# Kernel tuning notes

Measured on AMD Instinct MI355X. Metric: run time of the kernel, lower is better.

The kernel has to match this reference:

```python
"""Hybrid decoder layer with parallel head groups (Hymba-style) mixing two causal token mixers.

Each layer: pre-RMSNorm -> ONE combined input projection whose columns are partitioned into
  * head group A: MoBA block-sparse softmax attention (8 heads x 64, QK-norm, T5 relative bias,
    learned top-3 past-block choice + own causal block, gathered keys/values) with a SiLU gate path
  * head group B: gated DeltaNet (4 heads x 128, short causal depthwise conv on q/k/v, L2-normed q/k,
    per-head decay, chunked delta rule) with gated per-head RMSNorm output
Branch outputs are concatenated over head groups -> ONE output projection -> residual add.

Inputs:  x (BATCH, SEQ, D_MODEL) float32 plus learned parameters.
Output:  (BATCH, SEQ, D_MODEL).
"""
import math
import jax, jax.numpy as jnp
from jax import lax

D_MODEL = 1024
BATCH = 4
SEQ = 8192
DEPTH = 1

ATTN_HEADS = 8
ATTN_HEAD_DIM = 64
ATTN_WIDTH = ATTN_HEADS * ATTN_HEAD_DIM
MOBA_BLOCK = 256
MOBA_TOPK = 3
MOBA_Q_BLOCK = 64
REL_BUCKETS = 32
REL_MAX_DISTANCE = 128
DN_HEADS = 4
DN_HEAD_K = 128
DN_HEAD_V = 128
DN_QK_WIDTH = DN_HEADS * DN_HEAD_K
DN_V_WIDTH = DN_HEADS * DN_HEAD_V
DN_CONV_WIDTH = 4
DN_CONV_CH = 2 * DN_QK_WIDTH + DN_V_WIDTH
DN_CHUNK = 64
D_MIX = ATTN_WIDTH + DN_V_WIDTH
IN_COLS = 4 * ATTN_WIDTH + DN_CONV_CH + DN_V_WIDTH + 2 * DN_HEADS
EPS = 1e-6


def rms_norm(x, w):
    xf = x.astype(jnp.float32)
    y = xf * lax.rsqrt(jnp.mean(xf * xf, axis=-1, keepdims=True) + EPS)
    return (y * w.astype(jnp.float32)).astype(x.dtype)


def l2_norm(x):
    xf = x.astype(jnp.float32)
    return xf * lax.rsqrt(jnp.sum(xf * xf, axis=-1, keepdims=True) + EPS)


def t5_bucket(dist):
    """Unidirectional T5 bucket of distance (query_pos - key_pos >= 0)."""
    n = jnp.maximum(dist, 0)
    max_exact = REL_BUCKETS // 2
    nf = jnp.maximum(n, 1).astype(jnp.float32)
    large = max_exact + (jnp.log(nf / max_exact) / math.log(REL_MAX_DISTANCE / max_exact)
                         * (REL_BUCKETS - max_exact)).astype(jnp.int32)
    large = jnp.minimum(large, REL_BUCKETS - 1)
    return jnp.where(n < max_exact, n, large)


def causal_depthwise_conv(u, w):
    k_w, ch = w.shape
    return lax.conv_general_dilated(u, w[:, None, :], window_strides=(1,), padding=[(k_w - 1, 0)],
                                    dimension_numbers=('NWC', 'WIO', 'NWC'), feature_group_count=ch)


def moba_attention(q, k, v, rel_bias):
    """q, k, v: [B, H, S, D] (QK-normed). Each query attends to its own block (causal) plus the
    top-3 fully-past blocks scored by q . mean(k over block); selected blocks are gathered."""
    B, H, S, D = q.shape
    nb = -(-S // MOBA_BLOCK)
    s_pad = nb * MOBA_BLOCK
    padw = ((0, 0), (0, 0), (0, s_pad - S), (0, 0))
    q, k, v = jnp.pad(q, padw), jnp.pad(k, padw), jnp.pad(v, padw)
    k_blocks = k.reshape(B, H, nb, MOBA_BLOCK, D)
    v_blocks = v.reshape(B, H, nb, MOBA_BLOCK, D)
    n_gate = max(nb, MOBA_TOPK)
    k_mean = jnp.mean(k_blocks.astype(jnp.float32), axis=3)
    k_mean = jnp.pad(k_mean, ((0, 0), (0, 0), (0, n_gate - nb), (0, 0)))
    scale = D ** -0.5
    b_ix = jnp.arange(B)[:, None, None, None]
    h_ix = jnp.arange(H)[None, :, None, None]
    blk_ar = jnp.arange(MOBA_BLOCK)
    nqb = s_pad // MOBA_Q_BLOCK
    q_sweep = jnp.moveaxis(q.reshape(B, H, nqb, MOBA_Q_BLOCK, D), 2, 0)

    def one_query_block(args):
        qb, q_blk = args
        q_pos = qb * MOBA_Q_BLOCK + jnp.arange(MOBA_Q_BLOCK)
        own = (qb * MOBA_Q_BLOCK) // MOBA_BLOCK
        gate = jnp.einsum('bhqd,bhnd->bhqn', q_blk.astype(jnp.float32), k_mean)
        gate = jnp.where(jnp.arange(n_gate) < own, gate, -jnp.inf)
        _, idx = lax.top_k(gate, MOBA_TOPK)
        valid = idx < own
        idx = jnp.minimum(idx, nb - 1)
        k_sel = k_blocks[b_ix, h_ix, idx]
        v_sel = v_blocks[b_ix, h_ix, idx]
        s_sel = jnp.einsum('bhqd,bhqsjd->bhqsj', q_blk, k_sel).astype(jnp.float32) * scale
        dist_sel = q_pos[None, None, :, None, None] - (idx[..., None] * MOBA_BLOCK + blk_ar)
        s_sel = s_sel + rel_bias[t5_bucket(dist_sel), h_ix[..., None]]
        s_sel = jnp.where(valid[..., None], s_sel, -jnp.inf)
        k_own = lax.dynamic_index_in_dim(k_blocks, own, axis=2, keepdims=False)
        v_own = lax.dynamic_index_in_dim(v_blocks, own, axis=2, keepdims=False)
        dist_own = q_pos[:, None] - (own * MOBA_BLOCK + blk_ar)[None, :]
        s_own = (jnp.einsum('bhqd,bhjd->bhqj', q_blk, k_own).astype(jnp.float32) * scale
                 + jnp.moveaxis(rel_bias[t5_bucket(dist_own)], -1, 0))
        s_own = jnp.where(dist_own >= 0, s_own, -jnp.inf)
        logits = jnp.concatenate([s_own, s_sel.reshape(B, H, MOBA_Q_BLOCK, MOBA_TOPK * MOBA_BLOCK)], axis=-1)
        p = jax.nn.softmax(logits, axis=-1).astype(v.dtype)
        p_own = p[..., :MOBA_BLOCK]
        p_sel = p[..., MOBA_BLOCK:].reshape(B, H, MOBA_Q_BLOCK, MOBA_TOPK, MOBA_BLOCK)
        return (jnp.einsum('bhqj,bhjd->bhqd', p_own, v_own)
                + jnp.einsum('bhqsj,bhqsjd->bhqd', p_sel, v_sel))

    out = lax.map(one_query_block, (jnp.arange(nqb), q_sweep))
    out = jnp.moveaxis(out, 0, 2).reshape(B, H, s_pad, D)
    return out[:, :, :S]


def gated_delta_rule_chunked(q, k, v, g, beta):
    """S_t = a_t S_{t-1} (I - b_t k_t k_t^T) + b_t k_t v_t^T (state as k->v map), o_t = S_t^T q_t.
    q, k: [B,H,S,DK] L2-normed; v: [B,H,S,DV]; g: [B,H,S] log decay; beta: [B,H,S]. float32."""
    B, H, S, DK = q.shape
    DV = v.shape[-1]
    C = DN_CHUNK
    n = S // C
    q = (q * DK ** -0.5).reshape(B, H, n, C, DK)
    k = k.reshape(B, H, n, C, DK)
    v = v.reshape(B, H, n, C, DV)
    beta = beta.reshape(B, H, n, C)
    g = jnp.cumsum(g.reshape(B, H, n, C), axis=-1)
    incl = jnp.tril(jnp.ones((C, C), dtype=bool))
    strict = jnp.tril(jnp.ones((C, C), dtype=bool), k=-1)
    diff = g[..., :, None] - g[..., None, :]
    decay = jnp.where(incl, jnp.exp(jnp.where(incl, diff, 0.0)), 0.0)
    kb = k * beta[..., None]
    lmat = jnp.where(strict, jnp.einsum('bhnid,bhnjd->bhnij', kb, k) * decay, 0.0)
    amat = lmat + jnp.eye(C, dtype=jnp.float32)
    u = lax.linalg.triangular_solve(amat, v * beta[..., None], left_side=True, lower=True, unit_diagonal=True)
    w = lax.linalg.triangular_solve(amat, kb * jnp.exp(g)[..., None], left_side=True, lower=True, unit_diagonal=True)
    a_intra = jnp.einsum('bhnid,bhnjd->bhnij', q, k) * decay
    q_dec = q * jnp.exp(g)[..., None]
    k_dec = k * jnp.exp(g[..., -1:] - g)[..., None]
    g_last = jnp.exp(g[..., -1])

    def step(state, xs):
        q_i, a_i, w_i, u_i, k_i, gl_i = xs
        v_new = u_i - jnp.einsum('bhcd,bhde->bhce', w_i, state)
        o_i = jnp.einsum('bhcd,bhde->bhce', q_i, state) + jnp.einsum('bhcj,bhje->bhce', a_i, v_new)
        state = state * gl_i[..., None, None] + jnp.einsum('bhcd,bhce->bhde', k_i, v_new)
        return state, o_i

    xs = (jnp.moveaxis(q_dec, 2, 0), jnp.moveaxis(a_intra, 2, 0), jnp.moveaxis(w, 2, 0),
          jnp.moveaxis(u, 2, 0), jnp.moveaxis(k_dec, 2, 0), jnp.moveaxis(g_last, 2, 0))
    _, o = lax.scan(step, jnp.zeros((B, H, DK, DV), jnp.float32), xs)
    return jnp.moveaxis(o, 0, 2).reshape(B, H, S, DV)


def setup_inputs(seed: int = 0) -> dict:
    key = jax.random.key(seed)
    ks = jax.random.split(key, 12)
    f32 = jnp.float32
    x = jax.random.normal(ks[0], (BATCH, SEQ, D_MODEL), f32)
    rel_bias = 0.5 * jax.random.normal(ks[1], (REL_BUCKETS, ATTN_HEADS), f32)
    norm_w = 1.0 + 0.02 * jax.random.normal(ks[2], (DEPTH, D_MODEL), f32)
    w_in = jax.random.normal(ks[3], (DEPTH, D_MODEL, IN_COLS), f32) * D_MODEL ** -0.5
    q_norm_w = 1.0 + 0.02 * jax.random.normal(ks[4], (DEPTH, ATTN_HEAD_DIM), f32)
    k_norm_w = 1.0 + 0.02 * jax.random.normal(ks[5], (DEPTH, ATTN_HEAD_DIM), f32)
    conv_w = jax.random.normal(ks[6], (DEPTH, DN_CONV_WIDTH, DN_CONV_CH), f32) * DN_CONV_WIDTH ** -0.5
    a_log = jnp.log(jax.random.uniform(ks[7], (DEPTH, DN_HEADS), f32, minval=1.0, maxval=16.0))
    dt = jnp.exp(jax.random.uniform(ks[8], (DEPTH, DN_HEADS), f32,
                                    minval=math.log(1e-3), maxval=math.log(1e-1)))
    dt_bias = dt + jnp.log(-jnp.expm1(-dt))
    dn_norm_w = 1.0 + 0.02 * jax.random.normal(ks[9], (DEPTH, DN_HEAD_V), f32)
    w_out = jax.random.normal(ks[10], (DEPTH, D_MIX, D_MODEL), f32) * D_MIX ** -0.5
    return {"x": x, "rel_bias": rel_bias, "norm_w": norm_w, "w_in": w_in,
            "q_norm_w": q_norm_w, "k_norm_w": k_norm_w, "conv_w": conv_w,
            "a_log": a_log, "dt_bias": dt_bias, "dn_norm_w": dn_norm_w, "w_out": w_out}


def reference(x, rel_bias, norm_w, w_in, q_norm_w, k_norm_w, conv_w, a_log, dt_bias, dn_norm_w, w_out):
    B, S, _ = x.shape
    splits = [ATTN_WIDTH, 2 * ATTN_WIDTH, 3 * ATTN_WIDTH, 4 * ATTN_WIDTH,
              4 * ATTN_WIDTH + DN_CONV_CH, 4 * ATTN_WIDTH + DN_CONV_CH + DN_V_WIDTH,
              4 * ATTN_WIDTH + DN_CONV_CH + DN_V_WIDTH + DN_HEADS]
    for layer in range(DEPTH):
        h = rms_norm(x, norm_w[layer])
        proj = jnp.einsum('bsd,dc->bsc', h, w_in[layer])
        q_a, k_a, v_a, z_a, qkv_dn, z_dn, b_dn, a_dn = jnp.split(proj, splits, axis=-1)

        heads_a = lambda t: t.reshape(B, S, ATTN_HEADS, ATTN_HEAD_DIM).transpose(0, 2, 1, 3)
        qa = rms_norm(heads_a(q_a), q_norm_w[layer])
        ka = rms_norm(heads_a(k_a), k_norm_w[layer])
        va = heads_a(v_a)
        o_a = moba_attention(qa, ka, va, rel_bias)
        o_a = o_a.transpose(0, 2, 1, 3).reshape(B, S, ATTN_WIDTH)
        y_a = o_a * jax.nn.silu(z_a)

        qkv_dn = jax.nn.silu(causal_depthwise_conv(qkv_dn, conv_w[layer]))
        q_d, k_d, v_d = jnp.split(qkv_dn, [DN_QK_WIDTH, 2 * DN_QK_WIDTH], axis=-1)
        q_d = l2_norm(q_d.reshape(B, S, DN_HEADS, DN_HEAD_K)).transpose(0, 2, 1, 3)
        k_d = l2_norm(k_d.reshape(B, S, DN_HEADS, DN_HEAD_K)).transpose(0, 2, 1, 3)
        v_d = v_d.reshape(B, S, DN_HEADS, DN_HEAD_V).transpose(0, 2, 1, 3).astype(jnp.float32)
        beta = jax.nn.sigmoid(b_dn.astype(jnp.float32)).transpose(0, 2, 1)
        g = (-jnp.exp(a_log[layer].astype(jnp.float32))
             * jax.nn.softplus(a_dn.astype(jnp.float32) + dt_bias[layer].astype(jnp.float32))).transpose(0, 2, 1)
        o_d = gated_delta_rule_chunked(q_d, k_d, v_d, g, beta)
        o_d = o_d.transpose(0, 2, 1, 3).astype(x.dtype)
        o_d = rms_norm(o_d, dn_norm_w[layer]).reshape(B, S, DN_V_WIDTH)
        y_d = o_d * jax.nn.silu(z_dn)

        y = jnp.concatenate([y_a, y_d], axis=-1)
        x = x + jnp.einsum('bsc,cd->bsd', y, w_out[layer])
    return x
```

## Files before the change

### kernel.hip

```cpp
#include <hip/hip_runtime.h>
#include <stdint.h>
#include <math.h>
#include <cstdio>

typedef unsigned short bf16_t;
typedef short bf16x8 __attribute__((ext_vector_type(8)));
typedef float f32x4 __attribute__((ext_vector_type(4)));
typedef unsigned u32x4 __attribute__((ext_vector_type(4)));

constexpr int NB = 4, SEQ = 8192, DM = 1024, MTOK = NB * SEQ;
constexpr int AH = 8, AD = 64, AW = 512, NBLK = 32;
constexpr int DH = 4, DKH = 128, NCOL = 4104, DCONV = 1536;
constexpr float EPS = 1e-6f;
constexpr float LOG2E = 1.4426950408889634f;
constexpr float QSCALE = 0.125f * LOG2E;

constexpr size_t MiB = 1u << 20;
constexpr size_t WS_CTL = 0, CTL_BYTES = 1 * MiB;
constexpr size_t WS_KMEAN = 512 * 1024;
constexpr size_t WS_WT1 = 1 * MiB;
constexpr size_t WS_WT2 = 9 * MiB;
constexpr size_t WS_BETA = 11 * MiB;
constexpr size_t WS_GDEC = 11 * MiB + 512 * 1024;
constexpr size_t WS_QA = 12 * MiB, WS_KA = 44 * MiB, WS_VA = 76 * MiB;
constexpr size_t WS_ZA = 108 * MiB, WS_ZD = 140 * MiB;
constexpr size_t WS_QKVD = 172 * MiB;
constexpr size_t WS_QD = 268 * MiB, WS_KD = 300 * MiB, WS_VD = 332 * MiB;
constexpr size_t WS_REC = 268 * MiB;
constexpr size_t WS_GLB = 256 * 1024;
constexpr size_t WS_Y = 412 * MiB;
constexpr size_t WS_END = 476 * MiB;
constexpr size_t OUT_OD = 64 * MiB;

__device__ __forceinline__ unsigned short f2bf(float f) { unsigned u = __float_as_uint(f); return (unsigned short)((u + 0x7fffu + ((u >> 16) & 1u)) >> 16); }
__device__ __forceinline__ float bf2f(unsigned short u) { return __uint_as_float(((unsigned)u) << 16); }
__device__ __forceinline__ float wave_sum(float v) {
#pragma unroll
    for (int o = 1; o < 64; o <<= 1) v += __shfl_xor(v, o);
    return v;
}
__device__ __forceinline__ float silu_f(float x) { return x / (1.0f + __expf(-x)); }
__host__ __device__ __forceinline__ int wt1_logical(int p) { const int pn = p >> 8, t = p & 255, bj = t >> 7, wc = (t >> 5) & 3, i = t & 31; return 256 * pn + 64 * wc + 32 * bj + i; }
__host__ __device__ __forceinline__ int wt1_physical(int c) { const int pn = c >> 8, wc = (c >> 6) & 3, bj = (c >> 5) & 1, i = c & 31; return 256 * pn + 128 * bj + 32 * wc + i; }

__device__ __forceinline__ void wt_tile(const float* W, int ldw, bf16_t* WT, int kb, int pb, bool perm, float* lds, int tid) {
#pragma unroll 4
    for (int i = 0; i < 16; ++i) { const int kk = i * 4 + (tid >> 6), pp = tid & 63, p = pb * 64 + pp; const int c = perm ? wt1_logical(p) : p;
        lds[kk * 65 + pp] = W[(size_t)(kb * 64 + kk) * ldw + c]; }
    __syncthreads();
#pragma unroll 4
    for (int i = 0; i < 16; ++i) { const int pp = i * 4 + (tid >> 6), kk = tid & 63;
        WT[(size_t)(pb * 64 + pp) * 1024 + kb * 64 + kk] = f2bf(lds[kk * 65 + pp]); }
    __syncthreads();
}
__global__ void __launch_bounds__(256) k_wt(const float* w_in, const float* w_out, bf16_t* WT1, bf16_t* WT2) {
    __shared__ float lds[64 * 65];
    const int tid = threadIdx.x;
    for (int it = blockIdx.x; it < 1024 + 256; it += gridDim.x) {
        if (it < 1024) wt_tile(w_in, NCOL, WT1, it & 15, it >> 4, true, lds, tid);
        else { const int r = it - 1024; wt_tile(w_out, DM, WT2, r & 15, r >> 4, false, lds, tid); }
    }
}

__global__ void __launch_bounds__(256) k_rows(const float* x, const float* norm_w, const float* w_in, const float* a_log, const float* dt_bias,
                                              bf16_t* HN, float* BETA, float* GDEC) {
    __shared__ float w8[1024 * 8];
    const int tid = threadIdx.x, lane = tid & 63, wave = tid >> 6;
    for (int i = tid; i < 1024 * 8; i += 256) w8[i] = w_in[(size_t)(i >> 3) * NCOL + 4096 + (i & 7)];
    __syncthreads();
    f32x4 nw[4];
#pragma unroll
    for (int j = 0; j < 4; ++j) nw[j] = ((const f32x4*)norm_w)[lane + 64 * j];
    const int gw = blockIdx.x * 4 + wave, ngw = gridDim.x * 4;
    for (int row = gw; row < MTOK; row += ngw) {
        const f32x4* xr = (const f32x4*)(x + (size_t)row * DM) + lane;
        f32x4 v[4]; float ss = 0.f;
#pragma unroll
        for (int j = 0; j < 4; ++j) { v[j] = xr[64 * j]; ss += v[j][0] * v[j][0] + v[j][1] * v[j][1] + v[j][2] * v[j][2] + v[j][3] * v[j][3]; }
        ss = wave_sum(ss);
        const float rstd = 1.0f / sqrtf(ss * (1.0f / DM) + EPS);
        float d[8];
#pragma unroll
        for (int c = 0; c < 8; ++c) d[c] = 0.f;
#pragma unroll
        for (int j = 0; j < 4; ++j) {
            f32x4 h = v[j] * rstd * nw[j];
            unsigned lo = (unsigned)f2bf(h[0]) | ((unsigned)f2bf(h[1]) << 16), hi = (unsigned)f2bf(h[2]) | ((unsigned)f2bf(h[3]) << 16);
            *(uint2*)(HN + (size_t)row * DM + 4 * (lane + 64 * j)) = make_uint2(lo, hi);
#pragma unroll
            for (int e = 0; e < 4; ++e) { const float* wr = w8 + (4 * (lane + 64 * j) + e) * 8;
#pragma unroll
                for (int c = 0; c < 8; ++c) d[c] += h[e] * wr[c]; }
        }
#pragma unroll
        for (int c = 0; c < 8; ++c) d[c] = wave_sum(d[c]);
        if (lane < 4) {
            const int hh = lane; float bd = d[0], ad = d[4];
            if (hh == 1) { bd = d[1]; ad = d[5]; } else if (hh == 2) { bd = d[2]; ad = d[6]; } else if (hh == 3) { bd = d[3]; ad = d[7]; }
            const float beta = 1.0f / (1.0f + expf(-bd));
            const float z = ad + dt_bias[hh];
            const float sp = fmaxf(z, 0.f) + log1pf(expf(-fabsf(z)));
            const float g = -expf(a_log[hh]) * sp;
            const int b = row / SEQ, s = row % SEQ;
            BETA[(size_t)(b * DH + hh) * SEQ + s] = beta; GDEC[(size_t)(b * DH + hh) * SEQ + s] = g;
        }
    }
}

struct G1Out { bf16_t *QA, *KA, *VA, *ZA, *ZD, *QKVD; float* KMEAN; const float *qnw, *knw; };
__global__ void __launch_bounds__(256) k_gemm1(const bf16_t* HN, const bf16_t* WT1, G1Out o) {
    const int tid = threadIdx.x, lane = tid & 63, wave = tid >> 6, fr = lane & 15, fq = lane >> 4;
    const int rt = blockIdx.x >> 4, gq = blockIdx.x & 15, cg = gq * 4 + wave;
    f32x4 acc[2][4];
#pragma unroll
    for (int m = 0; m < 2; ++m)
#pragma unroll
        for (int n = 0; n < 4; ++n) acc[m][n] = (f32x4){0.f, 0.f, 0.f, 0.f};
    const bf16_t* ap[2]; const bf16_t* bp[4];
#pragma unroll
    for (int m = 0; m < 2; ++m) ap[m] = HN + (size_t)(rt * 32 + m * 16 + fr) * DM + 8 * fq;
#pragma unroll
    for (int n = 0; n < 4; ++n) bp[n] = WT1 + (size_t)wt1_physical(cg * 64 + n * 16 + fr) * DM + 8 * fq;
    for (int k0 = 0; k0 < DM; k0 += 32) {
        bf16x8 a[2], b[4];
#pragma unroll
        for (int m = 0; m < 2; ++m) a[m] = *(const bf16x8*)(ap[m] + k0);
#pragma unroll
        for (int n = 0; n < 4; ++n) b[n] = *(const bf16x8*)(bp[n] + k0);
#pragma unroll
        for (int m = 0; m < 2; ++m)
#pragma unroll
            for (int n = 0; n < 4; ++n) acc[m][n] = __builtin_amdgcn_mfma_f32_16x16x32_bf16(a[m], b[n], acc[m][n], 0, 0, 0);
    }
    const int row_base = rt * 32, b_ = row_base / SEQ;
    if (cg < 16) {
        const bool isq = cg < 8; const int head = cg & 7; const float* nwp = isq ? o.qnw : o.knw;
        float nwv[4];
#pragma unroll
        for (int n = 0; n < 4; ++n) nwv[n] = nwp[n * 16 + fr];
        float ksum[4] = {0.f, 0.f, 0.f, 0.f};
#pragma unroll
        for (int m = 0; m < 2; ++m)
#pragma unroll
            for (int r = 0; r < 4; ++r) {
                float ss = 0.f;
#pragma unroll
                for (int n = 0; n < 4; ++n) ss += acc[m][n][r] * acc[m][n][r];
                ss += __shfl_xor(ss, 1); ss += __shfl_xor(ss, 2); ss += __shfl_xor(ss, 4); ss += __shfl_xor(ss, 8);
                const float rs = 1.0f / sqrtf(ss * (1.0f / 64.0f) + EPS);
                const int row = row_base + m * 16 + fq * 4 + r, s = row % SEQ;
                bf16_t* dst = (isq ? o.QA : o.KA) + ((size_t)(b_ * AH + head) * SEQ + s) * AD;
#pragma unroll
                for (int n = 0; n < 4; ++n) { const float val = acc[m][n][r] * rs * nwv[n]; ksum[n] += val; dst[n * 16 + fr] = f2bf(isq ? val * QSCALE : val); }
            }
        if (!isq) {
            const int blk = (row_base % SEQ) >> 8;
#pragma unroll
            for (int n = 0; n < 4; ++n) { float t = ksum[n]; t += __shfl_xor(t, 16); t += __shfl_xor(t, 32);
                if (fq == 0) atomicAdd(o.KMEAN + ((size_t)(b_ * AH + head) * NBLK + blk) * AD + n * 16 + fr, t * (1.0f / 256.0f)); }
        }
    } else {
#pragma unroll
        for (int m = 0; m < 2; ++m)
#pragma unroll
            for (int r = 0; r < 4; ++r) {
                const int row = row_base + m * 16 + fq * 4 + r, s = row % SEQ;
#pragma unroll
                for (int n = 0; n < 4; ++n) {
                    const int c = cg * 64 + n * 16 + fr; const float val = acc[m][n][r];
                    if (c < 1536) { const int head = (c - 1024) >> 6; o.VA[((size_t)(b_ * AH + head) * SEQ + s) * AD + (c & 63)] = f2bf(val); }
                    else if (c < 2048) o.ZA[(size_t)row * AW + (c - 1536)] = f2bf(silu_f(val));
                    else if (c < 3584) o.QKVD[(size_t)row * DCONV + (c - 2048)] = f2bf(val);
                    else o.ZD[(size_t)row * AW + (c - 3584)] = f2bf(silu_f(val));
                }
            }
    }
}

__global__ void __launch_bounds__(256) k_gemm2(const bf16_t* Y, const bf16_t* WT2, const float* x, float* out) {
    const int tid = threadIdx.x, lane = tid & 63, wave = tid >> 6, fr = lane & 15, fq = lane >> 4;
    const int rt = blockIdx.x >> 2, gq = blockIdx.x & 3, cg = gq * 4 + wave;
    f32x4 acc[2][4];
#pragma unroll
    for (int m = 0; m < 2; ++m)
#pragma unroll
        for (int n = 0; n < 4; ++n) acc[m][n] = (f32x4){0.f, 0.f, 0.f, 0.f};
    const bf16_t* ap[2]; const bf16_t* bp[4];
#pragma unroll
    for (int m = 0; m < 2; ++m) ap[m] = Y + (size_t)(rt * 32 + m * 16 + fr) * DM + 8 * fq;
#pragma unroll
    for (int n = 0; n < 4; ++n) bp[n] = WT2 + (size_t)(cg * 64 + n * 16 + fr) * DM + 8 * fq;
    for (int k0 = 0; k0 < DM; k0 += 32) {
        bf16x8 a[2], b[4];
#pragma unroll
        for (int m = 0; m < 2; ++m) a[m] = *(const bf16x8*)(ap[m] + k0);
#pragma unroll
        for (int n = 0; n < 4; ++n) b[n] = *(const bf16x8*)(bp[n] + k0);
#pragma unroll
        for (int m = 0; m < 2; ++m)
#pragma unroll
            for (int n = 0; n < 4; ++n) acc[m][n] = __builtin_amdgcn_mfma_f32_16x16x32_bf16(a[m], b[n], acc[m][n], 0, 0, 0);
    }
#pragma unroll
    for (int m = 0; m < 2; ++m)
#pragma unroll
        for (int r = 0; r < 4; ++r) {
            const size_t row = rt * 32 + m * 16 + fq * 4 + r;
#pragma unroll
            for (int n = 0; n < 4; ++n) { const size_t idx = row * DM + cg * 64 + n * 16 + fr; out[idx] = x[idx] + acc[m][n][r]; }
        }
}

__global__ void __launch_bounds__(256) k_dn_prep(const bf16_t* QKVD, const float* conv_w, bf16_t* QD, bf16_t* KD, bf16_t* VD) {
    const int tid = threadIdx.x, lane = tid & 63, wave = tid >> 6;
    const int gw = blockIdx.x * 4 + wave, ngw = gridDim.x * 4;
    for (int it = gw; it < MTOK * DH; it += ngw) {
        const int row = it >> 2, hh = it & 3, b = row / SEQ, s = row % SEQ;
        float val[3][2];
#pragma unroll
        for (int part = 0; part < 3; ++part)
#pragma unroll
            for (int e = 0; e < 2; ++e) {
                const int cc = part * 512 + hh * 128 + lane + 64 * e; float a = 0.f;
#pragma unroll
                for (int j = 0; j < 4; ++j) { const int sj = s - 3 + j; if (sj >= 0) a += conv_w[j * DCONV + cc] * bf2f(QKVD[(size_t)(row - 3 + j) * DCONV + cc]); }
                val[part][e] = silu_f(a);
            }
        float sq = wave_sum(val[0][0] * val[0][0] + val[0][1] * val[0][1]);
        float sk = wave_sum(val[1][0] * val[1][0] + val[1][1] * val[1][1]);
        const float rq = (1.0f / sqrtf(sq + EPS)) * 0.08838834764831845f, rk = 1.0f / sqrtf(sk + EPS);
        const size_t base = ((size_t)(b * DH + hh) * SEQ + s) * DKH;
#pragma unroll
        for (int e = 0; e < 2; ++e) { QD[base + lane + 64 * e] = f2bf(val[0][e] * rq); KD[base + lane + 64 * e] = f2bf(val[1][e] * rk); VD[base + lane + 64 * e] = f2bf(val[2][e]); }
    }
}
__global__ void __launch_bounds__(128) k_dn_seq(const bf16_t* QD, const bf16_t* KD, const bf16_t* VD, const float* BETA, const float* GDEC, float* OD) {
    __shared__ __attribute__((aligned(16))) float kq[2][256];
    const int e = threadIdx.x, bh = blockIdx.x, b = bh >> 2, hh = bh & 3;
    float S[128];
#pragma unroll
    for (int d = 0; d < 128; ++d) S[d] = 0.f;
    const size_t base = (size_t)bh * SEQ * DKH;
    float kn = bf2f(KD[base + e]), qn = bf2f(QD[base + e]), vn_ = bf2f(VD[base + e]), gn = GDEC[(size_t)bh * SEQ], bn = BETA[(size_t)bh * SEQ];
    for (int t = 0; t < SEQ; ++t) {
        float* buf = kq[t & 1];
        buf[e] = kn; buf[128 + e] = qn;
        const float vt = vn_, alpha = __expf(gn), beta = bn;
        if (t + 1 < SEQ) { const size_t nx = base + (size_t)(t + 1) * DKH + e; kn = bf2f(KD[nx]); qn = bf2f(QD[nx]); vn_ = bf2f(VD[nx]); gn = GDEC[(size_t)bh * SEQ + t + 1]; bn = BETA[(size_t)bh * SEQ + t + 1]; }
        __syncthreads();
        float ks = 0.f;
#pragma unroll
        for (int d = 0; d < 128; d += 4) { const f32x4 k4 = *(const f32x4*)(buf + d); ks += k4[0] * S[d] + k4[1] * S[d + 1] + k4[2] * S[d + 2] + k4[3] * S[d + 3]; }
        const float vnew = beta * (vt - alpha * ks);
        float o = 0.f;
#pragma unroll
        for (int d = 0; d < 128; d += 4) { const f32x4 k4 = *(const f32x4*)(buf + d), q4 = *(const f32x4*)(buf + 128 + d);
#pragma unroll
            for (int i = 0; i < 4; ++i) { S[d + i] = alpha * S[d + i] + k4[i] * vnew; o += q4[i] * S[d + i]; } }
        OD[((size_t)b * SEQ + t) * AW + hh * 128 + e] = o;
    }
}

__device__ __forceinline__ int t5_bucket_dev(int n) {
    if (n < 16) return n;
    int bkt = 16;
    bkt += (n >= 19) + (n >= 21) + (n >= 24) + (n >= 27) + (n >= 31) + (n >= 35) + (n >= 40) + (n >= 46) + (n >= 52) + (n >= 59) + (n >= 67) + (n >= 77) + (n >= 87) + (n >= 99) + (n >= 113);
    return bkt;
}
__global__ void __launch_bounds__(256) k_attn(const bf16_t* QA, const bf16_t* KA, const bf16_t* VA, const float* KMEAN, const float* rel_bias,
                                              const float* qnw, const float* knw, const bf16_t* ZA, bf16_t* Y) {
    __shared__ float qs_all[4][64];
    __shared__ float bias_all[4][32];
    const int tid = threadIdx.x, lane = tid & 63, wave = tid >> 6;
    float* qs = qs_all[wave]; float* bt = bias_all[wave];
    const int gq = blockIdx.x * 4 + wave;
    const int bh = gq / SEQ, s = gq % SEQ, h = bh & 7, b = bh >> 3, own = s >> 8;
    float mq = fabsf(qnw[lane]), mk = fabsf(knw[lane]), mb = (lane < 32) ? rel_bias[lane * AH + h] : -1e30f;
#pragma unroll
    for (int o = 1; o < 64; o <<= 1) { mq = fmaxf(mq, __shfl_xor(mq, o)); mk = fmaxf(mk, __shfl_xor(mk, o)); mb = fmaxf(mb, __shfl_xor(mb, o)); }
    const float mref = (8.0f * mq * mk + mb) * LOG2E;
    qs[lane] = bf2f(QA[(size_t)gq * AD + lane]);
    if (lane < 32) bt[lane] = rel_bias[lane * AH + h] * LOG2E;
    __syncthreads();
    float gate = -INFINITY;
    if (lane < own) { const float* km = KMEAN + ((size_t)bh * NBLK + lane) * AD; float a = 0.f;
        for (int d = 0; d < 64; ++d) a += qs[d] * km[d];
        gate = a; }
    unsigned selmask = 0u;
    for (int r = 0; r < 3; ++r) {
        float bv = gate; int bi = lane;
#pragma unroll
        for (int o = 1; o < 64; o <<= 1) { const float ov = __shfl_xor(bv, o); const int oi = __shfl_xor(bi, o); if (ov > bv || (ov == bv && oi < bi)) { bv = ov; bi = oi; } }
        if (bv > -INFINITY) { selmask |= 1u << bi; if (lane == bi) gate = -INFINITY; }
    }
    selmask |= 1u << own;
    float l = 0.f, oacc = 0.f;
    const bf16_t* Kb = KA + (size_t)bh * SEQ * AD; const bf16_t* Vb = VA + (size_t)bh * SEQ * AD;
    for (int j = 0; j <= own; ++j) {
        if (!((selmask >> j) & 1u)) continue;
        for (int t4 = 0; t4 < 4; ++t4) {
            const int kpos = j * 256 + t4 * 64 + lane;
            const bf16_t* kr = Kb + (size_t)kpos * AD; float sc = 0.f;
#pragma unroll
            for (int c = 0; c < 8; ++c) { const bf16x8 kv = *(const bf16x8*)(kr + c * 8);
#pragma unroll
                for (int i = 0; i < 8; ++i) sc += qs[c * 8 + i] * bf2f((unsigned short)kv[i]); }
            const int dist = s - kpos; float p = 0.f;
            if (dist >= 0) p = exp2f(sc + bt[t5_bucket_dev(dist)] - mref);
            l += p;
            const bf16_t* vr = Vb + (size_t)(j * 256 + t4 * 64) * AD + lane;
#pragma unroll 8
            for (int k = 0; k < 64; ++k) oacc += __shfl(p, k) * bf2f(vr[(size_t)k * AD]);
        }
    }
    l = wave_sum(l);
    const size_t tok = (size_t)b * SEQ + s;
    const float yv = (oacc / l) * bf2f(ZA[tok * AW + h * 64 + lane]);
    Y[tok * DM + h * 64 + lane] = f2bf(yv);
}

__global__ void __launch_bounds__(256) k_ycomb(const float* OD, const float* dnw, const bf16_t* ZD, bf16_t* Y) {
    const int tid = threadIdx.x, lane = tid & 63, wave = tid >> 6;
    const int gw = blockIdx.x * 4 + wave, ngw = gridDim.x * 4;
    for (int it = gw; it < MTOK * DH; it += ngw) {
        const int row = it >> 2, hh = it & 3;
        const float a0 = OD[(size_t)row * AW + hh * 128 + lane], a1 = OD[(size_t)row * AW + hh * 128 + 64 + lane];
        const float ss = wave_sum(a0 * a0 + a1 * a1);
        const float rs = 1.0f / sqrtf(ss * (1.0f / 128.0f) + EPS);
        Y[(size_t)row * DM + 512 + hh * 128 + lane] = f2bf(a0 * rs * dnw[lane] * bf2f(ZD[(size_t)row * AW + hh * 128 + lane]));
        Y[(size_t)row * DM + 512 + hh * 128 + 64 + lane] = f2bf(a1 * rs * dnw[64 + lane] * bf2f(ZD[(size_t)row * AW + hh * 128 + 64 + lane]));
    }
}

namespace pg8 {
#define PG8_LAS __attribute__((address_space(3)))
constexpr int BM = 256, BK = 64, HALF = 128, HTB = HALF * BK * 2  , STAGE_BYTES = 8 * HTB, NXCD = 8, WGM = 8;

__host__ __device__ __forceinline__ int lds_byte(int r, int c) { const int st = (r >> 4) * 2 + (c >> 5), rr = r & 15, cc = c & 31, ob = rr * 64 + cc * 2; return st * 1024 + (ob ^ (((ob >> 9) & 1) << 5)); }
__host__ __device__ __forceinline__ void stage_rc(int b, int& R, int& C) { const int st = b / 1024, sb = b % 1024, swz = sb ^ (((sb >> 9) & 1) << 5); R = (st >> 1) * 16 + swz / 64; C = (st & 1) * 32 + (swz % 64) / 2; }
__host__ __device__ __forceinline__ int perm32(int rho) { const int n = rho >> 4, i = rho & 15; return 8 * (i >> 2) + 4 * n + (i & 3); }

struct Unit { int pm, pn; };
struct Gemm { const bf16_t* A; const bf16_t* Bt; int M, N, K; };

struct StaticOrder {
    int nM, nN, nwg, G, c;
    __host__ __device__ void init(int M, int N, int G_, int c_) { nM = M / BM; nN = N / BM; nwg = nM * nN; G = G_; c = c_; }
    __host__ __device__ bool next(int i, Unit& u) const {
        const long L = (long)i * G + c; if (L >= nwg) return false;
        int wgid = (int)L; { const int q = nwg / NXCD, r = nwg % NXCD, xcd = wgid % NXCD, off = wgid / NXCD; wgid = (xcd < r ? xcd * (q + 1) : r * (q + 1) + (xcd - r) * q) + off; }
        const int nig = WGM * nN, gid = wgid / nig, fm = gid * WGM, gsz = (nM - fm) < WGM ? (nM - fm) : WGM;
        u.pm = fm + ((wgid % nig) % gsz); u.pn = (wgid % nig) / gsz; return true;
    }
    __device__ __forceinline__ void a_ready(const Unit&) const {}
    __device__ __forceinline__ void done(const Unit&) const {}
};

__device__ __forceinline__ unsigned cvt_pk_bf16(float lo, float hi) { unsigned r; asm volatile("v_cvt_pk_bf16_f32 %0, %1, %2" : "=v"(r) : "v"(lo), "v"(hi)); return r; }
typedef float f32x2 __attribute__((ext_vector_type(2)));
template <class Epi, class Sched, bool ALIGN_EPI = false, bool SP2 = false>
__device__ __forceinline__ void gemm_phase(PG8_LAS unsigned char* lds, const Gemm g, const Sched& S, const Epi& E) {
    const int tid = threadIdx.x, wid = __builtin_amdgcn_readfirstlane(tid >> 6), lane = tid & 63, wr = wid >> 2, wc = wid & 3, fr = lane & 15, fq = lane >> 4;
    const int K = g.K, nt = K / BK;
    unsigned voffA[2], voffB[2];
#pragma unroll
    for (int i = 0; i < 2; ++i) { int R, C; stage_rc(tid * 16 + i * 8192, R, C); const int Rb = Epi::PERM ? ((R & ~31) + perm32(R & 31)) : R;
        voffA[i] = (unsigned)(R * K + C) * 2u; voffB[i] = (unsigned)(Rb * K + C) * 2u; }
    const size_t kstep = (size_t)(BK * 2);
    const size_t hstep = (size_t)HALF * K * 2;
    const size_t tstep = 2 * hstep;
    const unsigned ldsw = (unsigned)wid * 1024u;
    const int aoff = lds_byte(wr * 64 + fr, fq * 8), boff = lds_byte(wc * 32 + fr, fq * 8);
#define PG8_SA(b, h) (((b) * 2 + (h)) * HTB)
#define PG8_SB(b, h) ((4 + (b) * 2 + (h)) * HTB)
#define PG8_STAGE(bufoff, gbase, voff) do { _Pragma("unroll") for (int _i = 0; _i < 2; ++_i) \
        __builtin_amdgcn_global_load_lds((const unsigned*)((const char*)(gbase) + (voff)[_i]), (PG8_LAS unsigned*)(lds + (bufoff) + ldsw + _i * 8192), 16, 0, 0); } while (0)
#define PG8_LDA(dst, b, h) do { _Pragma("unroll") for (int m = 0; m < 4; ++m) _Pragma("unroll") for (int k = 0; k < 2; ++k) dst[m][k] = *(const PG8_LAS bf16x8*)(lds + PG8_SA(b, h) + aoff + m * 2048 + k * 1024); } while (0)
#define PG8_LDB(dst, b, h) do { _Pragma("unroll") for (int n = 0; n < 2; ++n) _Pragma("unroll") for (int k = 0; k < 2; ++k) dst[n][k] = *(const PG8_LAS bf16x8*)(lds + PG8_SB(b, h) + boff + n * 2048 + k * 1024); } while (0)
#define PG8_MMA(ai, bj, At, Bt) do { __builtin_amdgcn_s_setprio(1); _Pragma("unroll") for (int m = 0; m < 4; ++m) _Pragma("unroll") for (int n = 0; n < 2; ++n) _Pragma("unroll") for (int k = 0; k < 2; ++k) \
        acc[ai][bj][m][n] = __builtin_amdgcn_mfma_f32_16x16x32_bf16(Bt[n][k], At[m][k], acc[ai][bj][m][n], 0, 0, 0); __builtin_amdgcn_s_setprio(0); } while (0)
#define PG8_WAIT_V(n) asm volatile("s_waitcnt vmcnt(" #n ")" ::: "memory")
#define PG8_WAIT_L(n) asm volatile("s_waitcnt lgkmcnt(" #n ")" ::: "memory")
#define PG8_BAR __builtin_amdgcn_s_barrier()
#define PG8_SCHED __builtin_amdgcn_sched_barrier(0)
    Unit cur, nxt; int ui = 0;
    if (!S.next(0, cur)) return;
    f32x4 acc[2][2][4][2];
#pragma unroll
    for (int a = 0; a < 2; ++a)
#pragma unroll
        for (int b = 0; b < 2; ++b)
#pragma unroll
            for (int m = 0; m < 4; ++m)
#pragma unroll
                for (int n = 0; n < 2; ++n) acc[a][b][m][n] = (f32x4){0.f, 0.f, 0.f, 0.f};
    bf16x8 At[4][2], B0[2][2], B1[2][2];
    const char* cA = (const char*)g.A + (size_t)cur.pm * tstep; const char* cB = (const char*)g.Bt + (size_t)cur.pn * tstep;
    S.a_ready(cur);
    if constexpr (SP2) {
        PG8_STAGE(PG8_SB(0, 0), cB, voffB); PG8_STAGE(PG8_SB(0, 1), cB + hstep, voffB); PG8_STAGE(PG8_SA(0, 0), cA, voffA); PG8_STAGE(PG8_SA(0, 1), cA + hstep, voffA);
        if (wr == 1) PG8_BAR;
        PG8_WAIT_V(2); PG8_BAR;
        PG8_STAGE(PG8_SB(1, 0), cB + kstep, voffB); PG8_STAGE(PG8_SA(1, 0), cA + kstep, voffA); PG8_STAGE(PG8_SB(1, 1), cB + hstep + kstep, voffB);
        PG8_WAIT_V(6); PG8_BAR;
    } else {
        PG8_STAGE(PG8_SB(0, 0), cB, voffB); PG8_STAGE(PG8_SA(0, 0), cA, voffA); PG8_STAGE(PG8_SB(0, 1), cB + hstep, voffB); PG8_STAGE(PG8_SA(0, 1), cA + hstep, voffA);
        if (wr == 1) PG8_BAR;
        PG8_WAIT_V(4); PG8_BAR;
        PG8_STAGE(PG8_SB(1, 0), cB + kstep, voffB); PG8_STAGE(PG8_SA(1, 0), cA + kstep, voffA); PG8_STAGE(PG8_SB(1, 1), cB + hstep + kstep, voffB);
        PG8_WAIT_V(6); PG8_BAR;
    }
    for (;;) {
        const bool has_next = S.next(ui + 1, nxt);
        const char* nA = has_next ? (const char*)g.A + (size_t)nxt.pm * tstep : cA; const char* nB = has_next ? (const char*)g.Bt + (size_t)nxt.pn * tstep : cB;
        for (int t = 0; t < nt; t += 2) {
            const bool last = (t == nt - 2);
            const char* a1 = cA + (size_t)(t + 1) * kstep;
            const char* a2 = last ? nA : cA + (size_t)(t + 2) * kstep; const char* b2 = last ? nB : cB + (size_t)(t + 2) * kstep;
            const char* a3 = a2 + kstep; const char* b3 = b2 + kstep;
            if (last && has_next) S.a_ready(nxt);
            if constexpr (SP2) {
            PG8_LDB(B0, 0, 0); PG8_LDB(B1, 0, 1); PG8_SCHED; PG8_LDA(At, 0, 0); PG8_STAGE(PG8_SA(1, 1), a1 + hstep, voffA);
            PG8_WAIT_V(8); PG8_WAIT_L(0); PG8_BAR; PG8_MMA(0, 0, At, B0); PG8_MMA(0, 1, At, B1); PG8_BAR; PG8_SCHED;
            PG8_LDA(At, 0, 1); PG8_STAGE(PG8_SB(0, 0), b2, voffB); PG8_STAGE(PG8_SB(0, 1), b2 + hstep, voffB); PG8_STAGE(PG8_SA(0, 0), a2, voffA);
            PG8_WAIT_V(8); PG8_WAIT_L(0); PG8_BAR; PG8_MMA(1, 0, At, B0); PG8_MMA(1, 1, At, B1); PG8_BAR; PG8_SCHED;
            PG8_LDB(B0, 1, 0); PG8_LDB(B1, 1, 1); PG8_SCHED; PG8_LDA(At, 1, 0); PG8_STAGE(PG8_SA(0, 1), a2 + hstep, voffA);
            PG8_WAIT_V(8); PG8_WAIT_L(0); PG8_BAR; PG8_MMA(0, 0, At, B0); PG8_MMA(0, 1, At, B1); PG8_BAR; PG8_SCHED;
            PG8_LDA(At, 1, 1); PG8_STAGE(PG8_SB(1, 0), b3, voffB); PG8_STAGE(PG8_SB(1, 1), b3 + hstep, voffB); PG8_STAGE(PG8_SA(1, 0), a3, voffA);
            PG8_WAIT_V(8); PG8_WAIT_L(0); PG8_BAR; PG8_MMA(1, 0, At, B0); PG8_MMA(1, 1, At, B1); PG8_BAR; PG8_SCHED;
            } else {
            PG8_LDB(B0, 0, 0); PG8_SCHED; PG8_LDA(At, 0, 0); PG8_STAGE(PG8_SA(1, 1), a1 + hstep, voffA);
            PG8_WAIT_L(8); PG8_BAR; PG8_WAIT_L(0); PG8_MMA(0, 0, At, B0); PG8_BAR; PG8_SCHED;
            PG8_LDB(B1, 0, 1); PG8_STAGE(PG8_SB(0, 0), b2, voffB);
            PG8_BAR; PG8_WAIT_L(0); PG8_MMA(0, 1, At, B1); PG8_BAR;
            PG8_LDA(At, 0, 1); PG8_STAGE(PG8_SA(0, 0), a2, voffA);
            PG8_BAR; PG8_WAIT_L(0); PG8_MMA(1, 0, At, B0); PG8_BAR; PG8_SCHED;
            PG8_STAGE(PG8_SB(0, 1), b2 + hstep, voffB);
            PG8_WAIT_V(6); PG8_BAR; PG8_MMA(1, 1, At, B1); PG8_BAR;
            PG8_LDB(B0, 1, 0); PG8_SCHED; PG8_LDA(At, 1, 0); PG8_STAGE(PG8_SA(0, 1), a2 + hstep, voffA);
            PG8_WAIT_L(8); PG8_BAR; PG8_WAIT_L(0); PG8_MMA(0, 0, At, B0); PG8_BAR; PG8_SCHED;
            PG8_LDB(B1, 1, 1); PG8_STAGE(PG8_SB(1, 0), b3, voffB);
            PG8_BAR; PG8_WAIT_L(0); PG8_MMA(0, 1, At, B1); PG8_BAR;
            PG8_LDA(At, 1, 1); PG8_STAGE(PG8_SA(1, 0), a3, voffA);
            PG8_BAR; PG8_WAIT_L(0); PG8_MMA(1, 0, At, B0); PG8_BAR; PG8_SCHED;
            PG8_STAGE(PG8_SB(1, 1), b3 + hstep, voffB);
            PG8_WAIT_V(6); PG8_BAR; PG8_MMA(1, 1, At, B1); PG8_BAR;
            }
        }
        if constexpr (ALIGN_EPI) { if (wr == 0) PG8_BAR; }
        if constexpr (!Epi::AFTER_DRAIN) { E(acc, cur, wr, wc, fr, fq); S.done(cur); }
        if (!has_next) break;
#pragma unroll
        for (int a = 0; a < 2; ++a)
#pragma unroll
            for (int b = 0; b < 2; ++b)
#pragma unroll
                for (int m = 0; m < 4; ++m)
#pragma unroll
                    for (int n = 0; n < 2; ++n) acc[a][b][m][n] = (f32x4){0.f, 0.f, 0.f, 0.f};
        cur = nxt; cA = nA; cB = nB; ++ui;
        if constexpr (ALIGN_EPI) { if (wr == 1) PG8_BAR; }
    }
    PG8_WAIT_V(0);
    if constexpr (!ALIGN_EPI) { if (wr == 0) PG8_BAR; }
    PG8_BAR;
    if constexpr (Epi::AFTER_DRAIN) { E.fused(acc, cur, wr, wc, fr, fq, lds, wid, lane); S.done(cur); }
#undef PG8_SA
#undef PG8_SB
#undef PG8_STAGE
#undef PG8_LDA
#undef PG8_LDB
#undef PG8_MMA
#undef PG8_WAIT_V
#undef PG8_WAIT_L
#undef PG8_BAR
#undef PG8_SCHED
}
}

namespace pg8 {
__device__ __forceinline__ float fast_silu(float x) { return x * __builtin_amdgcn_rcpf(1.0f + __expf(-x)); }
struct EpiProj {
    static constexpr bool PERM = true, AFTER_DRAIN = false;
    bf16_t *QA, *KA, *VA, *ZA, *ZD, *QKVD; float* KMEAN; const float *qnw, *knw;
    __device__ __forceinline__ void operator()(const f32x4 (&acc)[2][2][4][2], const Unit& u, int wr, int wc, int fr, int fq) const {
        const int pn = u.pn, b = u.pm >> 5, blk = u.pm & 31;
        const int s0 = blk * 256 + wr * 64 + fr;
        const int row0 = u.pm * BM + wr * 64 + fr;
        if (pn < 4) {
            const bool isq = pn < 2; const int head = (pn & 1) * 4 + wc; const float* nwp = isq ? qnw : knw;
            f32x4 nw[2][2];
#pragma unroll
            for (int bj = 0; bj < 2; ++bj)
#pragma unroll
                for (int n = 0; n < 2; ++n) nw[bj][n] = *(const f32x4*)(nwp + 32 * bj + 8 * fq + 4 * n);
            f32x4 ksum[2][2];
#pragma unroll
            for (int bj = 0; bj < 2; ++bj)
#pragma unroll
                for (int n = 0; n < 2; ++n) ksum[bj][n] = (f32x4){0.f, 0.f, 0.f, 0.f};
            bf16_t* dbase = (isq ? QA : KA) + ((size_t)(b * 8 + head) * 8192) * 64 + 8 * fq;
            const float sc = isq ? 0.125f * 1.4426950408889634f : 1.0f;
#pragma unroll
            for (int ai = 0; ai < 2; ++ai)
#pragma unroll
                for (int m = 0; m < 4; ++m) {
                    float ss = 0.f;
#pragma unroll
                    for (int bj = 0; bj < 2; ++bj)
#pragma unroll
                        for (int n = 0; n < 2; ++n) { const f32x4 v = acc[ai][bj][m][n]; ss += (v[0] * v[0] + v[1] * v[1]) + (v[2] * v[2] + v[3] * v[3]); }
                    ss += __shfl_xor(ss, 16); ss += __shfl_xor(ss, 32);
                    const float rs = (1.0f / sqrtf(ss * (1.0f / 64.0f) + 1e-6f));
                    bf16_t* dst = dbase + (size_t)(s0 + ai * 128 + m * 16) * 64;
#pragma unroll
                    for (int bj = 0; bj < 2; ++bj) {
                        const f32x4 v0 = acc[ai][bj][m][0] * rs * nw[bj][0], v1 = acc[ai][bj][m][1] * rs * nw[bj][1];
                        ksum[bj][0] += v0; ksum[bj][1] += v1;
                        u32x4 w; w.x = cvt_pk_bf16(v0[0] * sc, v0[1] * sc); w.y = cvt_pk_bf16(v0[2] * sc, v0[3] * sc); w.z = cvt_pk_bf16(v1[0] * sc, v1[1] * sc); w.w = cvt_pk_bf16(v1[2] * sc, v1[3] * sc);
                        *(u32x4*)(dst + 32 * bj) = w;
                    }
                }
            if (!isq) {
                float* km = KMEAN + ((size_t)(b * 8 + head) * 32 + blk) * 64 + 8 * fq;
#pragma unroll
                for (int bj = 0; bj < 2; ++bj)
#pragma unroll
                    for (int n = 0; n < 2; ++n)
#pragma unroll
                        for (int e = 0; e < 4; ++e) {
                            float t = ksum[bj][n][e];
                            t += __shfl_xor(t, 1); t += __shfl_xor(t, 2); t += __shfl_xor(t, 4); t += __shfl_xor(t, 8);
                            if (fr == 0) atomicAdd(km + 32 * bj + 4 * n + e, t * (1.0f / 256.0f));
                        }
            }
        } else {
            bf16_t* dbase; size_t ld; int colb; bool act;
            if (pn < 6) { const int head = (pn - 4) * 4 + wc; dbase = VA + ((size_t)(b * 8 + head) * 8192 + blk * 256) * 64; ld = 64; colb = 0; act = false; }
            else if (pn < 8) { dbase = ZA + (size_t)(u.pm * BM) * 512; ld = 512; colb = (pn - 6) * 256 + wc * 64; act = true; }
            else if (pn < 14) { dbase = QKVD + (size_t)(u.pm * BM) * 1536; ld = 1536; colb = (pn - 8) * 256 + wc * 64; act = false; }
            else { dbase = ZD + (size_t)(u.pm * BM) * 512; ld = 512; colb = (pn - 14) * 256 + wc * 64; act = true; }
            const int rloc = wr * 64 + fr;
#pragma unroll
            for (int ai = 0; ai < 2; ++ai)
#pragma unroll
                for (int m = 0; m < 4; ++m) {
                    bf16_t* dst = dbase + (size_t)(rloc + ai * 128 + m * 16) * ld + colb + 8 * fq;
#pragma unroll
                    for (int bj = 0; bj < 2; ++bj) {
                        f32x4 v0 = acc[ai][bj][m][0], v1 = acc[ai][bj][m][1];
                        if (act) {
#pragma unroll
                            for (int e = 0; e < 4; ++e) { v0[e] = fast_silu(v0[e]); v1[e] = fast_silu(v1[e]); }
                        }
                        u32x4 w; w.x = cvt_pk_bf16(v0[0], v0[1]); w.y = cvt_pk_bf16(v0[2], v0[3]); w.z = cvt_pk_bf16(v1[0], v1[1]); w.w = cvt_pk_bf16(v1[2], v1[3]);
                        *(u32x4*)(dst + 32 * bj) = w;
                    }
                }
        }
        (void)row0;
    }
};
struct EpiOut {
    static constexpr bool PERM = false, AFTER_DRAIN = false;
    const float* X; float* O;
    __device__ __forceinline__ void operator()(const f32x4 (&acc)[2][2][4][2], const Unit& u, int wr, int wc, int fr, int fq) const {
        const int row0 = u.pm * BM + wr * 64 + fr, col0 = u.pn * BM + wc * 32 + 4 * fq;
#pragma unroll
        for (int ai = 0; ai < 2; ++ai)
#pragma unroll
            for (int m = 0; m < 4; ++m) { const size_t off = (size_t)(row0 + ai * HALF + m * 16) * 1024 + col0;
#pragma unroll
                for (int bj = 0; bj < 2; ++bj)
#pragma unroll
                    for (int n = 0; n < 2; ++n) { const f32x4 xv = *(const f32x4*)(X + off + bj * HALF + n * 16); *(f32x4*)(O + off + bj * HALF + n * 16) = xv + acc[ai][bj][m][n]; } }
    }
};
}

#define LAS __attribute__((address_space(3)))
constexpr int NWAVES = 8;
constexpr int RING_OFF = 0;
constexpr int LDS_BYTES = 163840;
constexpr int LDSCTL_OFF = LDS_BYTES - 1024, MISC_OFF = LDSCTL_OFF + 320;
constexpr int CW_BAR = 4096;

#define XB_TMO      128
#define XB_XCNT(j)  (256  + 64 * (j))
#define XB_XSUB(j)  (1280 + 64 * (j))
#define XB_XGEN(j)  (2304 + 64 * (j))
#define XB_TOP      3328
#define XB_TOPGEN   3392
#define XCD_BAR_WORDS 3456
#define XB_SPIN_CAP (1u << 18)
__device__ __forceinline__ unsigned xb_ld(unsigned* p)              { return __hip_atomic_load(p, __ATOMIC_RELAXED, __HIP_MEMORY_SCOPE_AGENT); }
__device__ __forceinline__ unsigned xb_add(unsigned* p, unsigned v) { return __hip_atomic_fetch_add(p, v, __ATOMIC_RELAXED, __HIP_MEMORY_SCOPE_AGENT); }
__device__ __forceinline__ unsigned xb_xcc_id() { return (unsigned)__builtin_amdgcn_s_getreg((3 << 11) | 20) & 0xFu; }
#define XB_SPIN(cond, bar) do { unsigned _sp = 0; while (cond) { __builtin_amdgcn_s_sleep(1); \
    if ((++_sp & 255u) == 0u) { if (xb_ld(&(bar)[XB_TMO])) break; if (_sp > XB_SPIN_CAP) { atomicAdd(&(bar)[XB_TMO], 1u); break; } } } } while (0)
struct XcdBarrier { unsigned* bar; unsigned x; volatile LAS unsigned* st; };
__device__ __forceinline__ XcdBarrier xcd_barrier_post(unsigned* bar, volatile LAS unsigned* st) {
    XcdBarrier b; b.bar = bar; b.x = xb_xcc_id(); b.st = st;
    if (threadIdx.x == 0) (void)xb_add(&bar[XB_XCNT(b.x)], 1u);
    return b;
}
__device__ __forceinline__ void xcd_barrier_complete(unsigned* bar, unsigned x, unsigned& nloc, unsigned& nx) {
    const unsigned G = gridDim.x * gridDim.y * gridDim.z;
    unsigned sum, cnt, mine, sp = 0u;
    for (;;) {
        sum = 0u; cnt = 0u; mine = 0u;
#pragma unroll
        for (unsigned j = 0; j < 16; ++j) { const unsigned c = xb_ld(&bar[XB_XCNT(j)]); sum += c; cnt += (c > 0u) ? 1u : 0u; mine = (j == x) ? c : mine; }
        if (sum == G) break;
        __builtin_amdgcn_s_sleep(1);
        if ((++sp & 255u) == 0u) { if (xb_ld(&bar[XB_TMO])) break; if (sp > XB_SPIN_CAP) { atomicAdd(&bar[XB_TMO], 1u); break; } }
    }
    nloc = mine > 0u ? mine : 1u; nx = cnt > 0u ? cnt : 1u;
}
__device__ __forceinline__ void xcd_barrier(const XcdBarrier& b) {
    asm volatile("s_waitcnt vmcnt(0)" ::: "memory");
    __syncthreads();
    if (threadIdx.x == 0) {
        unsigned* bar = b.bar;
        __builtin_amdgcn_s_waitcnt(0);
        unsigned nloc = b.st[0], nx = b.st[1];
        if (nloc == 0u) { xcd_barrier_complete(bar, b.x, nloc, nx); b.st[0] = nloc; b.st[1] = nx; }
        const unsigned old = xb_add(&bar[XB_XSUB(b.x)], 1u);
        const unsigned gen = old / nloc;
        if (old + 1u == (gen + 1u) * nloc) {
            __builtin_amdgcn_fence(__ATOMIC_RELEASE, "agent");
            asm volatile("s_waitcnt vmcnt(0)" ::: "memory");
            const unsigned og = xb_add(&bar[XB_TOP], 1u);
            const unsigned tg = og / nx;
            if (og + 1u == (tg + 1u) * nx) xb_add(&bar[XB_TOPGEN], 1u);
            else XB_SPIN(xb_ld(&bar[XB_TOPGEN]) == tg, bar);
            __builtin_amdgcn_fence(__ATOMIC_ACQUIRE, "agent");
            xb_add(&bar[XB_XGEN(b.x)], 1u);
            asm volatile("s_waitcnt vmcnt(0)" ::: "memory");
        } else {
            XB_SPIN(xb_ld(&bar[XB_XGEN(b.x)]) == gen, bar);
            __builtin_amdgcn_fence(__ATOMIC_ACQUIRE, "agent");
            asm volatile("s_waitcnt vmcnt(0)" ::: "memory");
        }
    }
    __syncthreads();
}

struct Ptrs {
    const float *x, *rel_bias, *norm_w, *w_in, *qnw, *knw, *conv_w, *a_log, *dt_bias, *dnw, *w_out;
    float* out; bf16_t* HN; bf16_t *WT1, *WT2; float *BETA, *GDEC, *KMEAN; bf16_t *QA, *KA, *VA, *ZA, *ZD, *QKVD, *QD, *KD, *VD; float* OD; bf16_t* Y; unsigned* ctl; unsigned char* REC; float* GLB;
};
__host__ __device__ inline Ptrs make_ptrs(void* const* d_in, void* d_out, unsigned char* ws) {
    Ptrs p;
    p.x = (const float*)d_in[0]; p.rel_bias = (const float*)d_in[1]; p.norm_w = (const float*)d_in[2]; p.w_in = (const float*)d_in[3]; p.qnw = (const float*)d_in[4]; p.knw = (const float*)d_in[5];
    p.conv_w = (const float*)d_in[6]; p.a_log = (const float*)d_in[7]; p.dt_bias = (const float*)d_in[8]; p.dnw = (const float*)d_in[9]; p.w_out = (const float*)d_in[10];
    p.out = (float*)d_out; p.HN = (bf16_t*)d_out;
    p.WT1 = (bf16_t*)(ws + WS_WT1); p.WT2 = (bf16_t*)(ws + WS_WT2); p.BETA = (float*)(ws + WS_BETA); p.GDEC = (float*)(ws + WS_GDEC); p.KMEAN = (float*)(ws + WS_KMEAN);
    p.QA = (bf16_t*)(ws + WS_QA); p.KA = (bf16_t*)(ws + WS_KA); p.VA = (bf16_t*)(ws + WS_VA); p.ZA = (bf16_t*)(ws + WS_ZA); p.ZD = (bf16_t*)(ws + WS_ZD); p.QKVD = (bf16_t*)(ws + WS_QKVD);
    p.QD = (bf16_t*)(ws + WS_QD); p.KD = (bf16_t*)(ws + WS_KD); p.VD = (bf16_t*)(ws + WS_VD); p.OD = (float*)((unsigned char*)d_out + OUT_OD); p.Y = (bf16_t*)(ws + WS_Y); p.ctl = (unsigned*)(ws + WS_CTL); p.REC = ws + WS_REC; p.GLB = (float*)(ws + WS_GLB);
    return p;
}


namespace dn {
using f32x16=__attribute__((ext_vector_type(16)))float;
typedef unsigned u32x2v __attribute__((ext_vector_type(2)));
constexpr int REC_NW=0, REC_QD=16384, REC_KT=32768, REC_AI=49152, REC_U=57344, REC_BYTES=73728;
constexpr int CH=64;
__device__ __forceinline__ int crow(int r,int hi){return (r&3)+8*(r>>2)+4*hi;}
typedef float f32x2_t __attribute__((ext_vector_type(2))); typedef __bf16 bf16x2_t __attribute__((ext_vector_type(2)));
__device__ __forceinline__ unsigned cvtpk(float lo,float hi){f32x2_t v={lo,hi};bf16x2_t b=__builtin_convertvector(v,bf16x2_t);return __builtin_bit_cast(unsigned,b);}
__device__ __forceinline__ float bflo(unsigned w){return __uint_as_float(w<<16);}
__device__ __forceinline__ float bfhi(unsigned w){return __uint_as_float(w&0xffff0000u);}
#define DN_MFMA32(a,b,c) __builtin_amdgcn_mfma_f32_32x32x16_bf16((a),(b),(c),0,0,0)
#define DN_MFMA4(a,b,c) __builtin_amdgcn_mfma_f32_16x16x4f32((a),(b),(c),0,0,0)
#define DN_BAR() asm volatile("s_waitcnt vmcnt(0) lgkmcnt(0)\n\ts_barrier":::"memory")

constexpr int P_QI=0, P_KI=16384, P_XT=32768, XT_LD=68, P_LF=P_XT+256*XT_LD*4, LF_LD=68, P_DF=P_LF+64*LF_LD*4, DF_LD=20, P_GC=P_DF+4*16*DF_LD*4, P_EG=P_GC+256, P_EKD=P_EG+256, P_BETA=P_EKD+256, P_END=P_BETA+256;
static_assert(P_END<=131072,"prep LDS");

__device__ __forceinline__ void prep_chunk(int c,const bf16_t*QKVD,const float*conv_w,const float*BETA,const float*GDEC,unsigned char*rec,float*GLB,LAS unsigned char*lds){
  const int tid=threadIdx.x; int lane=tid&63; asm volatile("":"+v"(lane));
  const int wid=__builtin_amdgcn_readfirstlane(tid>>6);
  const int bh=c>>7,n=c&127,b=bh>>2,h=bh&3,s0=n*CH; const size_t tok0=(size_t)b*SEQ+s0;
  LAS float*GC=(LAS float*)(lds+P_GC); LAS float*EG=(LAS float*)(lds+P_EG); LAS float*EKD=(LAS float*)(lds+P_EKD); LAS float*BT=(LAS float*)(lds+P_BETA);
  LAS float*XT=(LAS float*)(lds+P_XT); LAS float*LF=(LAS float*)(lds+P_LF); LAS float*DF=(LAS float*)(lds+P_DF);
  if(wid==0){
    float g=GDEC[(size_t)bh*SEQ+s0+lane];
    #pragma unroll
    for(int o=1;o<64;o<<=1){ const float t=__shfl_up(g,o); if(lane>=o)g+=t; }
    const float gl=__shfl(g,63);
    GC[lane]=g; EG[lane]=__expf(g); EKD[lane]=__expf(gl-g); BT[lane]=BETA[(size_t)bh*SEQ+s0+lane];
    if(lane==63)GLB[c]=__expf(g);
  }
  DN_BAR();
  {
    float cw[3][4][2];
    #pragma unroll
    for(int p=0;p<3;++p)
      #pragma unroll
      for(int j=0;j<4;++j){ const float2 w2=*(const float2*)(conv_w+j*DCONV+p*512+h*128+2*lane); cw[p][j][0]=w2.x; cw[p][j][1]=w2.y; }
    unsigned xr[3][11];
    #pragma unroll
    for(int rr=0;rr<11;++rr){ const int sp=s0+8*wid-3+rr;
      #pragma unroll
      for(int p=0;p<3;++p) xr[p][rr]=(sp>=0)?*(const unsigned*)(QKVD+(tok0+8*wid-3+rr)*DCONV+p*512+h*128+2*lane):0u; }
    #pragma unroll
    for(int i=0;i<8;++i){
      const int pos=8*wid+i;
      float v[3][2];
      #pragma unroll
      for(int p=0;p<3;++p){ float a0=0.f,a1=0.f;
        #pragma unroll
        for(int j=0;j<4;++j){ a0+=cw[p][j][0]*bflo(xr[p][i+j]); a1+=cw[p][j][1]*bfhi(xr[p][i+j]); }
        v[p][0]=a0*__builtin_amdgcn_rcpf(1.0f+__expf(-a0)); v[p][1]=a1*__builtin_amdgcn_rcpf(1.0f+__expf(-a1)); }
      const float sq=wave_sum(v[0][0]*v[0][0]+v[0][1]*v[0][1]), sk=wave_sum(v[1][0]*v[1][0]+v[1][1]*v[1][1]);
      const float rq=(1.0f/sqrtf(sq+EPS))*0.08838834764831845f, rk=1.0f/sqrtf(sk+EPS);
      const float q0=v[0][0]*rq,q1=v[0][1]*rq,k0=v[1][0]*rk,k1=v[1][1]*rk;
      const int ch=2*lane; const int off=((ch>>3)*64+pos)*16+(ch&7)*2;
      *(LAS unsigned*)(lds+P_QI+off)=cvtpk(q0,q1);
      *(LAS unsigned*)(lds+P_KI+off)=cvtpk(k0,k1);
      const float bt=BT[pos], be=bt*EG[pos];
      XT[(ch)*XT_LD+pos]=v[2][0]*bt; XT[(ch+1)*XT_LD+pos]=v[2][1]*bt;
      XT[(128+ch)*XT_LD+pos]=k0*be; XT[(128+ch+1)*XT_LD+pos]=k1*be;
    }
  }
  DN_BAR();
  {
    const int r32=lane&31,hi=lane>>5;
    if(wid<6){
      const int kind=wid/3, w3=wid%3;
      const int ta=(kind==0)?(w3==0?0:1):(w3==2?1:0);
      const int tb=(kind==0)?(w3==2?1:0):(w3==0?0:1);
      const LAS unsigned char*Ab=lds+P_KI+(32*ta+r32)*16+hi*1024;
      const LAS unsigned char*Bb=lds+(kind==0?P_KI:P_QI)+(32*tb+r32)*16+hi*1024;
      f32x16 acc=f32x16{};
      #pragma unroll
      for(int ks=0;ks<8;++ks){ const bf16x8 a=*(const LAS bf16x8*)(Ab+ks*2048), bb=*(const LAS bf16x8*)(Bb+ks*2048); acc=DN_MFMA32(a,bb,acc); }
      if(kind==0){
        const int j=32*tb+r32; const float gj=GC[j];
        #pragma unroll
        for(int r=0;r<16;++r){ const int i=32*ta+crow(r,0)+4*hi; const float val=(j<i)?BT[i]*acc[r]*__expf(GC[i]-gj):0.f; LF[i*LF_LD+j]=val; }
      } else {
        const int i=32*tb+r32; const float gi=GC[i];
        float o_[16];
        #pragma unroll
        for(int r=0;r<16;++r){ const int j=32*ta+crow(r,0)+4*hi; o_[r]=(j<=i)?acc[r]*__expf(gi-GC[j]):0.f; }
        #pragma unroll
        for(int s=0;s<2;++s){ u32x4 w; w.x=cvtpk(o_[8*s],o_[8*s+1]); w.y=cvtpk(o_[8*s+2],o_[8*s+3]); w.z=cvtpk(o_[8*s+4],o_[8*s+5]); w.w=cvtpk(o_[8*s+6],o_[8*s+7]);
          *(u32x4*)(rec+REC_AI+((tb*4+2*ta+s)*64+lane)*16)=w; }
      }
    } else {
      if(wid==6){
        #pragma unroll 4
        for(int f=0;f<16;++f){ const int i2=f>>3,ks=f&7,pos=32*i2+r32; const float e=EG[pos];
          const u32x2v lo=*(const LAS u32x2v*)(lds+P_QI+((2*ks)*64+pos)*16+8*hi), hi2=*(const LAS u32x2v*)(lds+P_QI+((2*ks+1)*64+pos)*16+8*hi);
          u32x4 w; w.x=cvtpk(bflo(lo.x)*e,bfhi(lo.x)*e); w.y=cvtpk(bflo(lo.y)*e,bfhi(lo.y)*e); w.z=cvtpk(bflo(hi2.x)*e,bfhi(hi2.x)*e); w.w=cvtpk(bflo(hi2.y)*e,bfhi(hi2.y)*e);
          *(u32x4*)(rec+REC_QD+(f*64+lane)*16)=w; }
      } else {
        #pragma unroll 2
        for(int f=0;f<16;++f){ const int t=f>>2,ks=f&3,dk=32*t+r32; const LAS unsigned short*kp=(const LAS unsigned short*)(lds+P_KI+(dk>>3)*1024+(dk&7)*2);
          float x[8];
          #pragma unroll
          for(int j=0;j<8;++j){ const int pos=16*ks+8*(j>>2)+4*hi+(j&3); x[j]=__uint_as_float(((unsigned)kp[pos*8])<<16)*EKD[pos]; }
          u32x4 w; w.x=cvtpk(x[0],x[1]); w.y=cvtpk(x[2],x[3]); w.z=cvtpk(x[4],x[5]); w.w=cvtpk(x[6],x[7]);
          *(u32x4*)(rec+REC_KT+(f*64+lane)*16)=w; }
      }
    }
  }
  DN_BAR();
  if(wid==0){
    const int bb=lane>>4,j=lane&15; float t[16];
    #pragma unroll
    for(int i=0;i<16;++i){ float s=(i==j)?1.0f:0.0f;
      #pragma unroll
      for(int m=0;m<i;++m) s-=LF[(16*bb+i)*LF_LD+16*bb+m]*t[m];
      t[i]=s; DF[(bb*16+i)*DF_LD+j]=s; }
  }
  DN_BAR();
  {
    const int cl=lane&15,g=lane>>4;
    #pragma unroll 1
    for(int cc=0;cc<2;++cc){
      const int ct=2*wid+cc, col=16*ct+cl;
      f32x4 Y[4];
      #pragma unroll
      for(int bb=0;bb<4;++bb){
        f32x4 acc=*(const LAS f32x4*)(XT+col*XT_LD+16*bb+4*g);
        #pragma unroll
        for(int c2=0;c2<bb;++c2){ const f32x4 La=*(const LAS f32x4*)(LF+(16*bb+cl)*LF_LD+16*c2+4*g);
          #pragma unroll
          for(int r=0;r<4;++r) acc=DN_MFMA4(-La[r],Y[c2][r],acc); }
        const f32x4 Da=*(const LAS f32x4*)(DF+(bb*16+cl)*DF_LD+4*g);
        f32x4 z=(f32x4){0.f,0.f,0.f,0.f};
        #pragma unroll
        for(int r=0;r<4;++r) z=DN_MFMA4(Da[r],acc[r],z);
        Y[bb]=z;
      }
      if(ct<8){
        const int dv=col,c4=dv>>5,r32=dv&31;
        #pragma unroll
        for(int bb=0;bb<4;++bb){ const int i2=bb>>1,rh=bb&1,hi2=g&1;
          const uint2 w=make_uint2(cvtpk(Y[bb][0],Y[bb][1]),cvtpk(Y[bb][2],Y[bb][3]));
          *(uint2*)(rec+REC_U+((((c4*2+i2)*2+rh)*64+hi2*32+r32)*8+4*(g>>1))*2)=w; }
      } else {
        const int kt=ct-8;
        #pragma unroll
        for(int bb=0;bb<4;++bb){
          f32x4 zt=(f32x4){0.f,0.f,0.f,0.f};
          #pragma unroll
          for(int r=0;r<4;++r) zt=DN_MFMA4(Y[bb][r],(cl==4*g+r)?-1.0f:0.0f,zt);
          const int pos=16*bb+cl,i2=pos>>5,r32=pos&31,hi2=g&1;
          const uint2 w=make_uint2(cvtpk(zt[0],zt[1]),cvtpk(zt[2],zt[3]));
          *(uint2*)(rec+REC_NW+(((i2*8+kt)*64+hi2*32+r32)*8+4*(g>>1))*2)=w; }
      }
    }
  }
  DN_BAR();
}

__device__ __forceinline__ void glds16(const void*gsrc,unsigned lds_dst){unsigned keep;
  asm volatile("s_mov_b32 %0, m0\n\ts_mov_b32 m0, %2\n\ts_nop 0\n\tglobal_load_lds_dwordx4 %1, off\n\ts_mov_b32 m0, %0":"=&s"(keep):"v"(gsrc),"s"(lds_dst):"memory");}
__device__ __forceinline__ bf16x8 pack8(const f32x16&x,int s){ u32x4 p; p.x=cvtpk(x[8*s],x[8*s+1]); p.y=cvtpk(x[8*s+2],x[8*s+3]); p.z=cvtpk(x[8*s+4],x[8*s+5]); p.w=cvtpk(x[8*s+6],x[8*s+7]); return __builtin_bit_cast(bf16x8,p); }

__device__ __forceinline__ void scan_head(int bh,const unsigned char*REC,const float*GLB,float*OD,char*shm){
  const int tid=threadIdx.x; int lane=tid&63; asm volatile("":"+v"(lane));
  const int wid=__builtin_amdgcn_readfirstlane(tid>>6);
  const int b=bh>>2,h=bh&3;
  const unsigned lds0=(unsigned)(uintptr_t)shm;
  const LAS unsigned char*ldsb=(const LAS unsigned char*)shm;
  const unsigned char*recb=REC+(size_t)bh*128*REC_BYTES;
  if(wid>=4){
    const int lw=wid-4;
    #define DN_FILL(nn,bufoff) do{ const unsigned char*src_=recb+(size_t)(nn)*REC_BYTES+lane*16; \
      _Pragma("unroll") for(int p=0;p<18;++p) glds16(src_+(lw+4*p)*1024,(unsigned)__builtin_amdgcn_readfirstlane(lds0+(bufoff)+(lw+4*p)*1024)); }while(0)
    DN_FILL(0,0);
    DN_BAR();
    for(int n=0;n<128;++n){
      if(n+1<128){ DN_FILL(n+1,((n+1)&1)*REC_BYTES); }
      DN_BAR();
    }
    #undef DN_FILL
  } else {
    const int c4=wid,r32=lane&31,hi=lane>>5;
    f32x16 S[4];
    #pragma unroll
    for(int t=0;t<4;++t)S[t]=f32x16{};
    float*odp=OD+((size_t)b*SEQ)*AW+h*128+32*c4+r32;
    float gl_next=GLB[bh*128];
    asm volatile("s_waitcnt lgkmcnt(0)\n\ts_barrier":::"memory");
    for(int n=0;n<128;++n){
      const LAS unsigned char*rb=ldsb+(n&1)*REC_BYTES+lane*16;
      const float gl=gl_next; gl_next=GLB[bh*128+((n+1)&127)];
      bf16x8 Sb[4][2];
      #pragma unroll
      for(int t=0;t<4;++t){ Sb[t][0]=pack8(S[t],0); Sb[t][1]=pack8(S[t],1); }
      #pragma unroll
      for(int t=0;t<4;++t)S[t]=S[t]*gl;
      f32x16 av[2],ao[2];
      #pragma unroll
      for(int i2=0;i2<2;++i2){
        #pragma unroll
        for(int rh=0;rh<2;++rh){ const u32x4 u=*(const LAS u32x4*)(rb+REC_U+(((c4*2+i2)*2+rh)*64)*16);
          #pragma unroll
          for(int q=0;q<4;++q){ av[i2][8*rh+2*q]=bflo(u[q]); av[i2][8*rh+2*q+1]=bfhi(u[q]); } }
        ao[i2]=f32x16{};
      }
      #pragma unroll
      for(int i2=0;i2<2;++i2)
        #pragma unroll
        for(int ks=0;ks<8;++ks){ const bf16x8 a=*(const LAS bf16x8*)(rb+REC_NW+(i2*8+ks)*1024); av[i2]=DN_MFMA32(a,Sb[ks>>1][ks&1],av[i2]); }
      #pragma unroll
      for(int i2=0;i2<2;++i2)
        #pragma unroll
        for(int ks=0;ks<8;++ks){ const bf16x8 a=*(const LAS bf16x8*)(rb+REC_QD+(i2*8+ks)*1024); ao[i2]=DN_MFMA32(a,Sb[ks>>1][ks&1],ao[i2]); }
      bf16x8 vb[2][2];
      #pragma unroll
      for(int i2=0;i2<2;++i2){ vb[i2][0]=pack8(av[i2],0); vb[i2][1]=pack8(av[i2],1); }
      #pragma unroll
      for(int i2=0;i2<2;++i2)
        #pragma unroll
        for(int ks=0;ks<4;++ks){ if((ks>>1)<=i2){ const bf16x8 a=*(const LAS bf16x8*)(rb+REC_AI+(i2*4+ks)*1024); ao[i2]=DN_MFMA32(a,vb[ks>>1][ks&1],ao[i2]); } }
      #pragma unroll
      for(int t=0;t<4;++t)
        #pragma unroll
        for(int ks=0;ks<4;++ks){ const bf16x8 a=*(const LAS bf16x8*)(rb+REC_KT+(t*4+ks)*1024); S[t]=DN_MFMA32(a,vb[ks>>1][ks&1],S[t]); }
      float*op=odp+(size_t)(n*CH+4*hi)*AW;
      #pragma unroll
      for(int i2=0;i2<2;++i2)
        #pragma unroll
        for(int r=0;r<16;++r) op[(size_t)(32*i2+crow(r,0))*AW]=ao[i2][r];
      asm volatile("s_waitcnt lgkmcnt(0)\n\ts_barrier":::"memory");
    }
  }
  DN_BAR();
}
#undef DN_MFMA32
#undef DN_MFMA4
#undef DN_BAR
}

namespace moba {
using bf16=unsigned short;
using s16x4=__attribute__((ext_vector_type(4)))short;
using f32x16=__attribute__((ext_vector_type(16)))float;
constexpr int D=64,NW=8,QBLK=32,QB=QBLK*NW,KVBLK=64,PITCH=64;
__device__ __forceinline__ int crow(int r,int hi){return (r&3)+8*(r>>2)+4*hi;}
#define SBAR() __builtin_amdgcn_sched_barrier(0)
constexpr int NSLOT=3, SLOTB=8192;
constexpr int LDS_K=0, LDS_V=NSLOT*SLOTB, LDS_WS=2*NSLOT*SLOTB, LDS_OST=LDS_WS+NW*64*4, LDS_TB=LDS_OST+NW*4096, LDS_UNIT=LDS_TB+512, LDS_BYTES=LDS_UNIT+64;
constexpr float NEGBIG=-1.0e30f;
__device__ __forceinline__ void glds16(const void*gsrc,unsigned lds_dst){unsigned keep;
  asm volatile("s_mov_b32 %0, m0\n\ts_mov_b32 m0, %2\n\ts_nop 0\n\tglobal_load_lds_dwordx4 %1, off\n\ts_mov_b32 m0, %0":"=&s"(keep):"v"(gsrc),"s"(lds_dst):"memory");}
typedef float f32x2_t __attribute__((ext_vector_type(2))); typedef __bf16 bf16x2_t __attribute__((ext_vector_type(2)));
__device__ __forceinline__ unsigned cvtpk_s(float lo,float hi){f32x2_t v={lo,hi};bf16x2_t b=__builtin_convertvector(v,bf16x2_t);return __builtin_bit_cast(unsigned,b);}
#define WAIT_BAR(N) asm volatile("s_waitcnt vmcnt(" #N ") lgkmcnt(0)\n\ts_barrier":::"memory")
__device__ __forceinline__ void qkt(f32x16&p0,f32x16&p1,const char*Kslot,const bf16x8*qr,int r32,int hi){
  const f32x16 negm=f32x16{};
  const char*kb=Kslot+hi*1024+r32*16;
  #pragma unroll
  for(int d0=0;d0<4;++d0){
    const bf16x8 b0=*reinterpret_cast<const bf16x8*>(kb+d0*2048);
    const bf16x8 b1=*reinterpret_cast<const bf16x8*>(kb+d0*2048+512);
    if(d0==0){p0=__builtin_amdgcn_mfma_f32_32x32x16_bf16(b0,qr[0],negm,0,0,0);p1=__builtin_amdgcn_mfma_f32_32x32x16_bf16(b1,qr[0],negm,0,0,0);}
    else{p0=__builtin_amdgcn_mfma_f32_32x32x16_bf16(b0,qr[d0],p0,0,0,0);p1=__builtin_amdgcn_mfma_f32_32x32x16_bf16(b1,qr[d0],p1,0,0,0);}}
}
typedef __attribute__((address_space(3))) const char* lds_cptr;
typedef short v4i16_t __attribute__((ext_vector_type(4)));
__device__ __forceinline__ void kload8(bf16x8*kf,lds_cptr kp){
  kf[0]=*(const __attribute__((address_space(3))) bf16x8*)(kp);      kf[1]=*(const __attribute__((address_space(3))) bf16x8*)(kp+512);
  kf[2]=*(const __attribute__((address_space(3))) bf16x8*)(kp+2048); kf[3]=*(const __attribute__((address_space(3))) bf16x8*)(kp+2560);
  kf[4]=*(const __attribute__((address_space(3))) bf16x8*)(kp+4096); kf[5]=*(const __attribute__((address_space(3))) bf16x8*)(kp+4608);
  kf[6]=*(const __attribute__((address_space(3))) bf16x8*)(kp+6144); kf[7]=*(const __attribute__((address_space(3))) bf16x8*)(kp+6656);
}
__device__ __forceinline__ void kload2(bf16x8*kf,lds_cptr kp,int j){ kf[2*j]=*(const __attribute__((address_space(3))) bf16x8*)(kp+j*2048); kf[2*j+1]=*(const __attribute__((address_space(3))) bf16x8*)(kp+j*2048+512); }
__device__ __forceinline__ s16x4 vtr(lds_cptr p){ return __builtin_bit_cast(s16x4,__builtin_amdgcn_ds_read_tr16_b64_v4i16((__attribute__((address_space(3))) v4i16_t*)p)); }
__device__ __forceinline__ void pv(f32x16*o,int vb,bf16x8 pa0,bf16x8 pa1,bf16x8 pa2,bf16x8 pa3){
  #pragma unroll
  for(int d0=0;d0<2;++d0){s16x4 lo[4],hi[4];
    #pragma unroll
    for(int ks=0;ks<4;++ks){
      asm volatile("ds_read_b64_tr_b16 %0,%1 offset:%c2":"=&v"(lo[ks]):"v"(vb),"i"(d0*4096+ks*1024):"memory");
      asm volatile("ds_read_b64_tr_b16 %0,%1 offset:%c2":"=&v"(hi[ks]):"v"(vb),"i"(d0*4096+ks*1024+512):"memory");}
    asm volatile("s_waitcnt lgkmcnt(0)":::"memory");SBAR();
    #define PK(k) (bf16x8){lo[k][0],lo[k][1],lo[k][2],lo[k][3],hi[k][0],hi[k][1],hi[k][2],hi[k][3]}
    o[d0]=__builtin_amdgcn_mfma_f32_32x32x16_bf16(pa0,PK(0),o[d0],0,0,0);
    o[d0]=__builtin_amdgcn_mfma_f32_32x32x16_bf16(pa1,PK(1),o[d0],0,0,0);
    o[d0]=__builtin_amdgcn_mfma_f32_32x32x16_bf16(pa2,PK(2),o[d0],0,0,0);
    o[d0]=__builtin_amdgcn_mfma_f32_32x32x16_bf16(pa3,PK(3),o[d0],0,0,0);
    #undef PK
  }
}
__device__ __forceinline__ void bandfix(f32x16&p0,f32x16&p1,int t,int qpos,int hi,const float*tb){
  const int kb=64*t+4*hi;
  #pragma unroll
  for(int r=0;r<16;++r){ const int kv=kb+(r&3)+8*(r>>2); const int d0=qpos-kv, d1=d0-32;
    const float b0=tb[d0<0?0:(d0>127?127:d0)], b1=tb[d1<0?0:(d1>127?127:d1)];
    p0[r]=d0<0?NEGBIG:p0[r]+b0; p1[r]=d1<0?NEGBIG:p1[r]+b1; if((r&3)==3)SBAR(); }
}

__device__ __forceinline__ void moba_unit(int bh,int qb,const bf16*QA,const bf16*__restrict__ KA,const bf16*__restrict__ VA,const float*KMEAN,const float*rel_bias,const float*qnw,const float*knw,
                                          const bf16*ZA,bf16*Y,char*shm){
  const int tid=threadIdx.x; int lane=tid&63; asm volatile("":"+v"(lane));
  const int r32=lane&31,hi=lane>>5; const int wid=__builtin_amdgcn_readfirstlane(tid>>6);
  const int b=bh>>3,h=bh&7; const int q0=qb*QB;
  const bf16*Qw=QA+((size_t)bh*SEQ+q0+wid*QBLK)*PITCH;
  const bf16*Kh=KA+(size_t)bh*SEQ*PITCH,*Vh=VA+(size_t)bh*SEQ*PITCH;
  const unsigned lds0=(unsigned)(uintptr_t)shm;
  float*tb=(float*)(shm+LDS_TB);
  const bf16*ksrc=Kh+(long)lane*PITCH+wid*8;
  const bf16*vsrc=Vh+(long)(16*(wid&3)+(lane>>2))*PITCH+(wid>>2)*32+(lane&3)*8;
  const unsigned kdst=lds0+LDS_K+wid*1024, vdst=lds0+LDS_V+wid*1024;
  #define DMA_K(t,slot) glds16(ksrc+(long)(t)*KVBLK*PITCH,(unsigned)__builtin_amdgcn_readfirstlane(kdst+(slot)))
  #define DMA_V(t,slot) glds16(vsrc+(long)(t)*KVBLK*PITCH,(unsigned)__builtin_amdgcn_readfirstlane(vdst+(slot)))
  const int vb0=(int)(lds0+LDS_V)+((lane>>4)&1)*32+(lane&3)*8+(4*hi+((lane&15)>>2))*64;
  const char*Kbase=shm+LDS_K; bf16x8 kf[8];
  const lds_cptr shm3=(lds_cptr)shm; const lds_cptr kp0=shm3+LDS_K+hi*1024+r32*16; const lds_cptr vp0=shm3+LDS_V+((lane>>4)&1)*32+(lane&3)*8+(4*hi+((lane&15)>>2))*64;
  const int NT=(q0+QB)/KVBLK;
  DMA_K(0,0);DMA_V(0,0);DMA_K(1,SLOTB);
  bf16x8 qr[4];
  #pragma unroll
  for(int d0=0;d0<4;++d0)qr[d0]=*reinterpret_cast<const bf16x8*>(&Qw[(long)r32*PITCH+d0*16+hi*8]);
  const float L2E=1.4426950408889634f;
  if(tid<128) tb[tid]=(rel_bias[t5_bucket_dev(tid)*8+h]-rel_bias[31*8+h])*L2E;
  unsigned selmask;
  { f32x16 gt=f32x16{};
    const float*km=KMEAN+((size_t)bh*32+r32)*64+hi*8;
    #pragma unroll
    for(int d0=0;d0<4;++d0){ const f32x4 ka=*(const f32x4*)(km+d0*16), kb_=*(const f32x4*)(km+d0*16+4);
      u32x4 w; w.x=cvtpk_s(ka[0],ka[1]); w.y=cvtpk_s(ka[2],ka[3]); w.z=cvtpk_s(kb_[0],kb_[1]); w.w=cvtpk_s(kb_[2],kb_[3]);
      gt=__builtin_amdgcn_mfma_f32_32x32x16_bf16(__builtin_bit_cast(bf16x8,w),qr[d0],gt,0,0,0); }
    float a1=-INFINITY,a2=-INFINITY,a3=-INFINITY;
    const int qbh=qb-4*hi;
    #pragma unroll
    for(int r=0;r<16;++r){ float x=gt[r]; if(crow(r,0)>=qbh)x=-INFINITY; gt[r]=x;
      const float t_=fminf(a1,x); a1=fmaxf(a1,x); const float u_=fminf(a2,t_); a2=fmaxf(a2,t_); a3=fmaxf(a3,u_); }
    const float b1=__shfl_xor(a1,32),b2=__shfl_xor(a2,32),b3=__shfl_xor(a3,32);
    const float th=fmaxf(fmaxf(a3,b3),fmaxf(fminf(a2,b1),fminf(a1,b2)));
    unsigned m_=0u;
    #pragma unroll
    for(int r=0;r<16;++r){ if(gt[r]>=th&&gt[r]>-INFINITY)m_|=1u<<crow(r,0); }
    m_<<=4*hi;
    selmask=m_|(unsigned)__shfl_xor((int)m_,32);
  }
  float l_reg=0.f;f32x16 o[2];o[0]=f32x16{};o[1]=f32x16{};
  const int qpos=q0+wid*QBLK+r32;
  #define MSK(tt) (((((tt)>>2)==qb)||((selmask>>((tt)>>2))&1u))?0xffffffffu:0u)
  #define BANDFIX(P0,P1,t) do{ if((t)>=NT-6){ bandfix(P0,P1,(t),qpos,hi,tb); } }while(0)
  f32x16 pA0,pA1,pB0,pB1;
  int sl_prev=0,sl_cur=0,sl_next=SLOTB;
  #define ROT() do{sl_prev=sl_cur;sl_cur=sl_next;sl_next=(sl_next==(NSLOT-1)*SLOTB)?0:sl_next+SLOTB;}while(0)
  DMA_K(2,2*SLOTB);
  WAIT_BAR(3);
  qkt(pA0,pA1,Kbase,qr,r32,hi);asm volatile("s_nop 15\n\ts_nop 7":"+v"(pA0),"+v"(pA1));BANDFIX(pA0,pA1,0);
  _Pragma("unroll") for(int r=0;r<16;++r)pA0[r]=__builtin_amdgcn_exp2f(pA0[r]);
  _Pragma("unroll") for(int r=0;r<16;++r)pA1[r]=__builtin_amdgcn_exp2f(pA1[r]);
  WAIT_BAR(0);
  DMA_K(3,0);DMA_V(1,SLOTB);
  ROT();
  kload8(kf,kp0+sl_cur);
  WAIT_BAR(2);
  s16x4 vlo[8],vhi[8]; u32x4 pw0,pw1,pw2,pw3;
  #define PKW(P,B) (cvtpk_s(P[B],P[B+1])&mk_)
  #define PAF(k) __builtin_bit_cast(bf16x8,pw##k)
  #define VFR(i) (bf16x8){vlo[i][0],vlo[i][1],vlo[i][2],vlo[i][3],vhi[i][0],vhi[i][1],vhi[i][2],vhi[i][3]}
  #define PIN(x) asm volatile("":"+v"(x))
  #define GAPA(MF,A0,A1,A2,A3,W0,W1,PW) do{ MF; sacc+=A0; sacc+=A1; sacc+=A2; sacc+=A3; PIN(sacc); W0; W1; PIN(PW); SBAR(); }while(0)
  #define EX(v) __builtin_amdgcn_exp2f(v)
  #define GAPB(MF,X,B) do{ MF; X[B]=EX(X[B]); X[B+1]=EX(X[B+1]); X[B+2]=EX(X[B+2]); X[B+3]=EX(X[B+3]); PIN(X); SBAR(); }while(0)
  #define VRD(i) do{ vlo[i]=vtr(vp_+(((i)>>2)*4096+((i)&3)*1024)); vhi[i]=vtr(vp_+(((i)>>2)*4096+((i)&3)*1024+512)); }while(0)
  #define KRD(G,j) do{ if(G){ kload2(kf,kp0+sl_next,j); SBAR(); } }while(0)
  #define STEP(C0,C1,P0,P1,t,GK,GV,GL) do{ SBAR(); \
    const lds_cptr vp_=vp0+sl_prev; const unsigned mk_=MSK((t)-1); const f32x16 zc_=f32x16{}; \
    VRD(0); SBAR(); float sacc=(P0[0]+P0[1]); \
    GAPA(C0=__builtin_amdgcn_mfma_f32_32x32x16_bf16(kf[0],qr[0],zc_,0,0,0), P0[2],P0[3],P0[4],P0[5],     pw0[0]=PKW(P0,0), pw0[1]=PKW(P0,2), pw0); \
    VRD(4); SBAR(); GAPA(C1=__builtin_amdgcn_mfma_f32_32x32x16_bf16(kf[1],qr[0],zc_,0,0,0), P0[6],P0[7],P0[8],P0[9],     pw0[2]=PKW(P0,4), pw0[3]=PKW(P0,6), pw0); \
    VRD(1); SBAR(); GAPA(C0=__builtin_amdgcn_mfma_f32_32x32x16_bf16(kf[2],qr[1],C0,0,0,0),   P0[10],P0[11],P0[12],P0[13], pw1[0]=PKW(P0,8), pw1[1]=PKW(P0,10), pw1); \
    VRD(5); SBAR(); GAPA(C1=__builtin_amdgcn_mfma_f32_32x32x16_bf16(kf[3],qr[1],C1,0,0,0),   P0[14],P0[15],P1[0],P1[1],   pw1[2]=PKW(P0,12),pw1[3]=PKW(P0,14), pw1); \
    VRD(2); SBAR(); GAPA(C0=__builtin_amdgcn_mfma_f32_32x32x16_bf16(kf[4],qr[2],C0,0,0,0),   P1[2],P1[3],P1[4],P1[5],     pw2[0]=PKW(P1,0), pw2[1]=PKW(P1,2), pw2); \
    VRD(6); SBAR(); GAPA(C1=__builtin_amdgcn_mfma_f32_32x32x16_bf16(kf[5],qr[2],C1,0,0,0),   P1[6],P1[7],P1[8],P1[9],     pw2[2]=PKW(P1,4), pw2[3]=PKW(P1,6), pw2); \
    VRD(3); SBAR(); GAPA(C0=__builtin_amdgcn_mfma_f32_32x32x16_bf16(kf[6],qr[3],C0,0,0,0),   P1[10],P1[11],P1[12],P1[13], pw3[0]=PKW(P1,8), pw3[1]=PKW(P1,10), pw3); \
    VRD(7); SBAR(); GAPA(C1=__builtin_amdgcn_mfma_f32_32x32x16_bf16(kf[7],qr[3],C1,0,0,0),   P1[14],P1[15],0.f,0.f,       pw3[2]=PKW(P1,12),pw3[3]=PKW(P1,14), pw3); \
    l_reg+=__uint_as_float(__float_as_uint(sacc)&mk_); \
    if(GK){DMA_K((t)+3,sl_cur);} if(GV){DMA_V((t)+1,sl_next);} \
    BANDFIX(C0,C1,t); \
    SBAR(); \
    GAPB(o[0]=__builtin_amdgcn_mfma_f32_32x32x16_bf16(PAF(0),VFR(0),o[0],0,0,0), C0,0); \
    GAPB(o[1]=__builtin_amdgcn_mfma_f32_32x32x16_bf16(PAF(0),VFR(4),o[1],0,0,0), C0,4); \
    KRD(GL,0); GAPB(o[0]=__builtin_amdgcn_mfma_f32_32x32x16_bf16(PAF(1),VFR(1),o[0],0,0,0), C0,8); \
    KRD(GL,1); GAPB(o[1]=__builtin_amdgcn_mfma_f32_32x32x16_bf16(PAF(1),VFR(5),o[1],0,0,0), C0,12); \
    KRD(GL,2); GAPB(o[0]=__builtin_amdgcn_mfma_f32_32x32x16_bf16(PAF(2),VFR(2),o[0],0,0,0), C1,0); \
    KRD(GL,3); GAPB(o[1]=__builtin_amdgcn_mfma_f32_32x32x16_bf16(PAF(2),VFR(6),o[1],0,0,0), C1,4); \
    GAPB(o[0]=__builtin_amdgcn_mfma_f32_32x32x16_bf16(PAF(3),VFR(3),o[0],0,0,0), C1,8); \
    GAPB(o[1]=__builtin_amdgcn_mfma_f32_32x32x16_bf16(PAF(3),VFR(7),o[1],0,0,0), C1,12); \
    }while(0)
  int t=1;
  #undef BANDFIX
  #define BANDFIX(P0,P1,t) do{}while(0)
  for(;t+7<NT;t+=2){
    STEP(pB0,pB1,pA0,pA1,t,true,true,true);     WAIT_BAR(2); ROT();
    STEP(pA0,pA1,pB0,pB1,t+1,true,true,true);   WAIT_BAR(2); ROT();
  }
  #undef BANDFIX
  #define BANDFIX(P0,P1,t) do{ if((t)>=NT-6){ bandfix(P0,P1,(t),qpos,hi,tb); } }while(0)
  #define ENDW(tt) do{ if((tt)+3<NT){WAIT_BAR(2);} else if((tt)+2<NT){WAIT_BAR(1);} else {WAIT_BAR(0);} }while(0)
  for(;t+1<NT;t+=2){
    STEP(pB0,pB1,pA0,pA1,t,(t+3<NT),(t+1<NT),(t+1<NT));       ENDW(t);   ROT();
    STEP(pA0,pA1,pB0,pB1,t+1,(t+4<NT),(t+2<NT),(t+2<NT));     ENDW(t+1); ROT();
  }
  STEP(pB0,pB1,pA0,pA1,NT-1,false,false,false);
  { const unsigned mk_=0xffffffffu; float sacc=pB0[0]+pB0[1]; _Pragma("unroll") for(int r=2;r<16;++r)sacc+=pB0[r]; _Pragma("unroll") for(int r=0;r<16;++r)sacc+=pB1[r]; l_reg+=sacc;
    pw0=(u32x4){PKW(pB0,0),PKW(pB0,2),PKW(pB0,4),PKW(pB0,6)};pw1=(u32x4){PKW(pB0,8),PKW(pB0,10),PKW(pB0,12),PKW(pB0,14)};pw2=(u32x4){PKW(pB1,0),PKW(pB1,2),PKW(pB1,4),PKW(pB1,6)};pw3=(u32x4){PKW(pB1,8),PKW(pB1,10),PKW(pB1,12),PKW(pB1,14)};
    SBAR(); pv(o,vb0+sl_cur,PAF(0),PAF(1),PAF(2),PAF(3)); }
  #undef PKW
  #undef PAF
  #undef VFR
  #undef PIN
  #undef GAPA
  #undef GAPB
  #undef EX
  #undef VRD
  #undef KRD
  #undef STEP
  #undef ENDW
  #undef BANDFIX
  #undef MSK
  l_reg+=__shfl_xor(l_reg,32);
  int lane2=threadIdx.x&63; asm volatile("":"+v"(lane2));
  const int r32e=lane2&31,hie=lane2>>5;
  float*wsf=(float*)(shm+LDS_WS)+wid*64;
  if(hie==0)wsf[32+r32e]=l_reg;asm volatile("s_waitcnt lgkmcnt(0)":::"memory");
  float rli[16];
  #pragma unroll
  for(int r=0;r<16;++r)rli[r]=__builtin_amdgcn_rcpf(wsf[32+crow(r,0)+4*hie]);
  { bf16*stg=(bf16*)(shm+LDS_OST)+wid*2048;
    bf16*stgw=stg+(4*hie)*64+r32e;
    #pragma unroll
    for(int r=0;r<16;++r){
      #pragma unroll
      for(int d0=0;d0<2;++d0)stgw[crow(r,0)*64+d0*32]=f2bf(o[d0][r]*rli[r]);}
    asm volatile("s_waitcnt lgkmcnt(0)":::"memory");
    const size_t tok0=(size_t)b*SEQ+q0+wid*QBLK;
    #pragma unroll
    for(int i=0;i<4;++i){const int row=i*8+(lane2>>3),ch=lane2&7; const u32x4 v=*(const u32x4*)(stg+row*64+ch*8);
      const u32x4 z=*(const u32x4*)(ZA+(tok0+row)*512+h*64+ch*8); u32x4 w;
      #pragma unroll
      for(int e=0;e<4;++e){ const float lo_=__uint_as_float(v[e]<<16)*__uint_as_float(z[e]<<16), hi_=__uint_as_float(v[e]&0xffff0000u)*__uint_as_float(z[e]&0xffff0000u); w[e]=cvtpk_s(lo_,hi_); }
      *(u32x4*)(Y+(tok0+row)*1024+h*64+ch*8)=w; } }
  asm volatile("s_waitcnt lgkmcnt(0)\n\ts_barrier":::"memory");
  #undef DMA_K
  #undef DMA_V
  #undef ROT
}
__device__ __forceinline__ void moba_phase(char*lds,const Ptrs&P,unsigned*qctl){
  const int tid=threadIdx.x; volatile unsigned*uw=(volatile unsigned*)(lds+LDS_UNIT);
  const unsigned x0=xb_xcc_id()&7u;
  for(unsigned qi=0;qi<8u;){
    const unsigned x=(x0+qi)&7u;
    if(tid==0){ const unsigned k=__hip_atomic_fetch_add(qctl+64*x,1u,__ATOMIC_RELAXED,__HIP_MEMORY_SCOPE_AGENT); uw[0]=k; }
    asm volatile("s_waitcnt vmcnt(0) lgkmcnt(0)\n\ts_barrier":::"memory");
    const unsigned k=uw[0];
    asm volatile("s_waitcnt lgkmcnt(0)\n\ts_barrier":::"memory");
    if(k>=128u){ ++qi; continue; }
    const int qb=31-(int)(k>>2), bh=(int)x+8*(int)(k&3u);
    moba_unit(bh,qb,P.QA,P.KA,P.VA,P.KMEAN,P.rel_bias,P.qnw,P.knw,P.ZA,P.Y,lds);
  }
}
#undef SBAR
#undef WAIT_BAR
}
constexpr int CW_AQ = 8192;
__device__ __forceinline__ void p0_phase(const Ptrs& P, LAS unsigned char* lds, int tid, int G) {
    const int lane = tid & 63, wave = tid >> 6;
    LAS float* scr = (LAS float*)lds;
    for (int it = blockIdx.x; it < 1024 + 256; it += G) {
        const bool first = it < 1024; const int r = first ? it : it - 1024; const int kb = r & 15, pb = r >> 4;
        const float* W = first ? P.w_in : P.w_out; const int ldw = first ? NCOL : DM; bf16_t* WT = first ? P.WT1 : P.WT2;
#pragma unroll 4
        for (int i = 0; i < 8; ++i) { const int kk = i * 8 + (tid >> 6), pp = tid & 63, p = pb * 64 + pp; const int c = first ? wt1_logical(p) : p;
            scr[kk * 65 + pp] = W[(size_t)(kb * 64 + kk) * ldw + c]; }
        __syncthreads();
#pragma unroll 4
        for (int i = 0; i < 8; ++i) { const int pp = i * 8 + (tid >> 6), kk = tid & 63;
            WT[(size_t)(pb * 64 + pp) * 1024 + kb * 64 + kk] = f2bf(scr[kk * 65 + pp]); }
        __syncthreads();
    }
    LAS float* w8 = (LAS float*)(lds + 32768);
    for (int i = tid; i < 1024 * 8; i += 512) w8[i] = P.w_in[(size_t)(i >> 3) * NCOL + 4096 + (i & 7)];
    __syncthreads();
    f32x4 nw[4];
#pragma unroll
    for (int j = 0; j < 4; ++j) nw[j] = ((const f32x4*)P.norm_w)[lane + 64 * j];
    const int gw = blockIdx.x * NWAVES + wave, ngw = G * NWAVES;
    for (int row = gw; row < MTOK; row += ngw) {
        const f32x4* xr = (const f32x4*)(P.x + (size_t)row * DM) + lane;
        f32x4 v[4]; float ss = 0.f;
#pragma unroll
        for (int j = 0; j < 4; ++j) { v[j] = xr[64 * j]; ss += v[j][0] * v[j][0] + v[j][1] * v[j][1] + v[j][2] * v[j][2] + v[j][3] * v[j][3]; }
        ss = wave_sum(ss);
        const float rstd = 1.0f / sqrtf(ss * (1.0f / DM) + EPS);
        float d[8];
#pragma unroll
        for (int c = 0; c < 8; ++c) d[c] = 0.f;
#pragma unroll
        for (int j = 0; j < 4; ++j) {
            f32x4 h = v[j] * rstd * nw[j];
            unsigned lo = (unsigned)f2bf(h[0]) | ((unsigned)f2bf(h[1]) << 16), hi = (unsigned)f2bf(h[2]) | ((unsigned)f2bf(h[3]) << 16);
            *(uint2*)(P.HN + (size_t)row * DM + 4 * (lane + 64 * j)) = make_uint2(lo, hi);
#pragma unroll
            for (int e = 0; e < 4; ++e) { const LAS f32x4* wr = (const LAS f32x4*)(w8 + (4 * (lane + 64 * j) + e) * 8); const f32x4 wa = wr[0], wb = wr[1];
#pragma unroll
                for (int c = 0; c < 4; ++c) { d[c] += h[e] * wa[c]; d[4 + c] += h[e] * wb[c]; } }
        }
#pragma unroll
        for (int c = 0; c < 8; ++c) d[c] = wave_sum(d[c]);
        if (lane < 4) {
            const int hh = lane; float bd = d[0], ad = d[4];
            if (hh == 1) { bd = d[1]; ad = d[5]; } else if (hh == 2) { bd = d[2]; ad = d[6]; } else if (hh == 3) { bd = d[3]; ad = d[7]; }
            const float beta = 1.0f / (1.0f + expf(-bd));
            const float z = ad + P.dt_bias[hh];
            const float sp = fmaxf(z, 0.f) + log1pf(expf(-fabsf(z)));
            const float g = -expf(P.a_log[hh]) * sp;
            const int b = row / SEQ, s = row % SEQ;
            P.BETA[(size_t)(b * DH + hh) * SEQ + s] = beta; P.GDEC[(size_t)(b * DH + hh) * SEQ + s] = g;
        }
    }
    __syncthreads();
}

struct Args { const float* in[11]; float* out; unsigned char* ws; int ph_lo, ph_hi; };
__global__ void __launch_bounds__(NWAVES * 64, 2) mega(Args args) {
    extern __shared__ __attribute__((aligned(16))) unsigned char lds_raw[];
    LAS unsigned char* lds = (LAS unsigned char*)lds_raw;
    const int tid = threadIdx.x, G = gridDim.x;
    void* din[11];
#pragma unroll
    for (int i = 0; i < 11; ++i) din[i] = (void*)args.in[i];
    const Ptrs P = make_ptrs(din, args.out, args.ws);
    volatile LAS unsigned* MISC = (volatile LAS unsigned*)(lds + MISC_OFF);
    for (int u = tid; u < (LDS_BYTES - LDSCTL_OFF) / 4; u += NWAVES * 64) ((LAS unsigned*)(lds + LDSCTL_OFF))[u] = 0u;
    __syncthreads();
    XcdBarrier bar = xcd_barrier_post(P.ctl + CW_BAR, MISC + 8);
    const int lo = args.ph_lo, hi = args.ph_hi;
#define IN(k) (lo <= (k) && (k) < hi)
#define BOTH(k) (IN(k) && IN((k) + 1))
    if (IN(0)) { p0_phase(P, lds, tid, G); if (BOTH(0)) xcd_barrier(bar); }
    if (IN(1)) {
        pg8::Gemm g{P.HN, P.WT1, MTOK, 4096, DM}; pg8::StaticOrder S; S.init(MTOK, 4096, G, (int)blockIdx.x);
        pg8::EpiProj E{P.QA, P.KA, P.VA, P.ZA, P.ZD, P.QKVD, P.KMEAN, P.qnw, P.knw};
        pg8::gemm_phase<pg8::EpiProj, pg8::StaticOrder, true, true>(lds + RING_OFF, g, S, E);
        if (BOTH(1)) xcd_barrier(bar);
    }
    if (IN(2)) {
        for (int c = blockIdx.x; c < 2048; c += G) dn::prep_chunk(c, P.QKVD, P.conv_w, P.BETA, P.GDEC, P.REC + (size_t)c * dn::REC_BYTES, P.GLB, lds);
        if (BOTH(2)) xcd_barrier(bar);
    }
    if (IN(3)) {
        if (blockIdx.x < 16) dn::scan_head((int)blockIdx.x, P.REC, P.GLB, P.OD, (char*)lds_raw);
        moba::moba_phase((char*)lds_raw, P, P.ctl + CW_AQ);
        if (BOTH(3)) xcd_barrier(bar);
    }
    if (IN(4)) {
        const int lane = tid & 63, wave = tid >> 6;
        const float w0 = P.dnw[lane], w1 = P.dnw[64 + lane];
        for (int it = blockIdx.x * NWAVES + wave; it < MTOK * DH; it += G * NWAVES) {
            const int row = it >> 2, hh = it & 3;
            const float a0 = P.OD[(size_t)row * AW + hh * 128 + lane], a1 = P.OD[(size_t)row * AW + hh * 128 + 64 + lane];
            const float ss = wave_sum(a0 * a0 + a1 * a1);
            const float rs = 1.0f / sqrtf(ss * (1.0f / 128.0f) + EPS);
            P.Y[(size_t)row * DM + 512 + hh * 128 + lane] = f2bf(a0 * rs * w0 * bf2f(P.ZD[(size_t)row * AW + hh * 128 + lane]));
            P.Y[(size_t)row * DM + 512 + hh * 128 + 64 + lane] = f2bf(a1 * rs * w1 * bf2f(P.ZD[(size_t)row * AW + hh * 128 + 64 + lane]));
        }
        if (BOTH(4)) xcd_barrier(bar);
    }
    if (IN(5)) {
        pg8::Gemm g{P.Y, P.WT2, MTOK, DM, DM}; pg8::StaticOrder S; S.init(MTOK, DM, G, (int)blockIdx.x);
        pg8::EpiOut E{P.x, P.out};
        pg8::gemm_phase<pg8::EpiOut, pg8::StaticOrder, true, true>(lds + RING_OFF, g, S, E);
    }
#undef IN
#undef BOTH
}

extern "C" void kernel_launch(void* const* d_in, const int* in_sizes, int n_in, void* d_out, int out_size, void* d_ws, size_t ws_size, hipStream_t stream) {
    static int grid = 0;
    if (grid == 0) {
        if (n_in != 11 || ws_size < WS_END) { fprintf(stderr, "kernel_launch: unexpected inputs / workspace (%d, %zu)\n", n_in, ws_size); grid = -1; return; }
        int dev = 0, cus = 0;
        if (hipGetDevice(&dev) != hipSuccess || hipDeviceGetAttribute(&cus, hipDeviceAttributeMultiprocessorCount, dev) != hipSuccess) { grid = -1; return; }
        if (hipFuncSetAttribute((const void*)mega, hipFuncAttributeMaxDynamicSharedMemorySize, LDS_BYTES) != hipSuccess) { fprintf(stderr, "kernel_launch: hipFuncSetAttribute failed\n"); grid = -1; return; }
        grid = cus;
    }
    if (grid < 0) return;
    unsigned char* ws = (unsigned char*)d_ws;
    const Ptrs P = make_ptrs(d_in, d_out, ws);
    (void)hipMemsetAsync(ws + WS_CTL, 0, CTL_BYTES, stream);
    Args a{};
    for (int i = 0; i < 11; ++i) a.in[i] = (const float*)d_in[i];
    a.out = (float*)d_out; a.ws = ws;
    a.ph_lo = 0; a.ph_hi = 6;
    hipLaunchKernelGGL(mega, dim3(grid), dim3(NWAVES * 64), LDS_BYTES, stream, a);
}
```

Measured before the change: 995.8 us.

## Overlap DeltaNet prep with scan via per-chunk flags and fuse output norm

Merges the DeltaNet prep, chunk scan, output-norm/gate and MoBA phases into one phase. A shared work queue hands out MoBA routing items and prep chunks, and per-chunk ready flags let the scan heads start consuming chunks while prep is still running. This removes two grid-wide barriers. The scan also fuses the gated RMSNorm and Z multiply directly into its epilogue, so it no longer writes and re-reads the fp32 OD buffer. It reworks MoBA into separate routing and KV-unit passes and hand-schedules the scan MFMA sequence. The cost is spin-wait synchronisation, write-through stores, and more complex LDS usage, with a risk of stalls or ordering bugs.

Result: faster. 912.9 us (-8.3%).

```diff
diff --git a/kernel.hip b/kernel.hip
--- a/kernel.hip
+++ b/kernel.hip
@@ -332,6 +332,9 @@
     }
 }
 
+
+#define CBAR_ALL() do{ asm volatile("s_waitcnt vmcnt(0) lgkmcnt(0)":::"memory"); __builtin_amdgcn_s_barrier(); asm volatile("":::"memory"); }while(0)
+#define CBAR_LDS() do{ asm volatile("s_waitcnt lgkmcnt(0)":::"memory"); __builtin_amdgcn_s_barrier(); asm volatile("":::"memory"); }while(0)
 namespace pg8 {
 #define PG8_LAS __attribute__((address_space(3)))
 constexpr int BM = 256, BK = 64, HALF = 128, HTB = HALF * BK * 2  , STAGE_BYTES = 8 * HTB, NXCD = 8, WGM = 8;
@@ -648,7 +651,7 @@
 
 struct Ptrs {
     const float *x, *rel_bias, *norm_w, *w_in, *qnw, *knw, *conv_w, *a_log, *dt_bias, *dnw, *w_out;
-    float* out; bf16_t* HN; bf16_t *WT1, *WT2; float *BETA, *GDEC, *KMEAN; bf16_t *QA, *KA, *VA, *ZA, *ZD, *QKVD, *QD, *KD, *VD; float* OD; bf16_t* Y; unsigned* ctl; unsigned char* REC; float* GLB;
+    float* out; bf16_t* HN; bf16_t *WT1, *WT2; float *BETA, *GDEC, *KMEAN; bf16_t *QA, *KA, *VA, *ZA, *ZD, *QKVD, *QD, *KD, *VD; float* OD; bf16_t* Y; unsigned* ctl; unsigned char* REC; float* GLB; unsigned* SEL; unsigned short* LIST; float* LP; bf16_t* OPART;
 };
 __host__ __device__ inline Ptrs make_ptrs(void* const* d_in, void* d_out, unsigned char* ws) {
     Ptrs p;
@@ -658,6 +661,7 @@
     p.WT1 = (bf16_t*)(ws + WS_WT1); p.WT2 = (bf16_t*)(ws + WS_WT2); p.BETA = (float*)(ws + WS_BETA); p.GDEC = (float*)(ws + WS_GDEC); p.KMEAN = (float*)(ws + WS_KMEAN);
     p.QA = (bf16_t*)(ws + WS_QA); p.KA = (bf16_t*)(ws + WS_KA); p.VA = (bf16_t*)(ws + WS_VA); p.ZA = (bf16_t*)(ws + WS_ZA); p.ZD = (bf16_t*)(ws + WS_ZD); p.QKVD = (bf16_t*)(ws + WS_QKVD);
     p.QD = (bf16_t*)(ws + WS_QD); p.KD = (bf16_t*)(ws + WS_KD); p.VD = (bf16_t*)(ws + WS_VD); p.OD = (float*)((unsigned char*)d_out + OUT_OD); p.Y = (bf16_t*)(ws + WS_Y); p.ctl = (unsigned*)(ws + WS_CTL); p.REC = ws + WS_REC; p.GLB = (float*)(ws + WS_GLB);
+    { unsigned char* o8 = (unsigned char*)d_out; p.SEL = (unsigned*)o8; p.LIST = (unsigned short*)(o8 + 1 * MiB); p.LP = (float*)(o8 + 17 * MiB); p.OPART = (bf16_t*)(o8 + 21 * MiB); }
     return p;
 }
 
@@ -674,12 +678,14 @@
 __device__ __forceinline__ float bfhi(unsigned w){return __uint_as_float(w&0xffff0000u);}
 #define DN_MFMA32(a,b,c) __builtin_amdgcn_mfma_f32_32x32x16_bf16((a),(b),(c),0,0,0)
 #define DN_MFMA4(a,b,c) __builtin_amdgcn_mfma_f32_16x16x4f32((a),(b),(c),0,0,0)
-#define DN_BAR() asm volatile("s_waitcnt vmcnt(0) lgkmcnt(0)\n\ts_barrier":::"memory")
+#define DN_BAR() CBAR_ALL()
+__device__ __forceinline__ void st16_wt(void*p,u32x4 v){ asm volatile("global_store_dwordx4 %0, %1, off sc1\n\ts_nop 1"::"v"(p),"v"(v):"memory"); }
+__device__ __forceinline__ void st8_wt(void*p,unsigned lo,unsigned hi){ __hip_atomic_store((unsigned long long*)p,((unsigned long long)hi<<32)|lo,__ATOMIC_RELAXED,__HIP_MEMORY_SCOPE_AGENT); }
 
 constexpr int P_QI=0, P_KI=16384, P_XT=32768, XT_LD=68, P_LF=P_XT+256*XT_LD*4, LF_LD=68, P_DF=P_LF+64*LF_LD*4, DF_LD=20, P_GC=P_DF+4*16*DF_LD*4, P_EG=P_GC+256, P_EKD=P_EG+256, P_BETA=P_EKD+256, P_END=P_BETA+256;
 static_assert(P_END<=131072,"prep LDS");
 
-__device__ __forceinline__ void prep_chunk(int c,const bf16_t*QKVD,const float*conv_w,const float*BETA,const float*GDEC,unsigned char*rec,float*GLB,LAS unsigned char*lds){
+__device__ __forceinline__ void prep_chunk(int c,const bf16_t*QKVD,const float*conv_w,const float*BETA,const float*GDEC,unsigned char*rec,float*GLB,unsigned*flags,LAS unsigned char*lds){
   const int tid=threadIdx.x; int lane=tid&63; asm volatile("":"+v"(lane));
   const int wid=__builtin_amdgcn_readfirstlane(tid>>6);
   const int bh=c>>7,n=c&127,b=bh>>2,h=bh&3,s0=n*CH; const size_t tok0=(size_t)b*SEQ+s0;
@@ -691,7 +697,7 @@
     for(int o=1;o<64;o<<=1){ const float t=__shfl_up(g,o); if(lane>=o)g+=t; }
     const float gl=__shfl(g,63);
     GC[lane]=g; EG[lane]=__expf(g); EKD[lane]=__expf(gl-g); BT[lane]=BETA[(size_t)bh*SEQ+s0+lane];
-    if(lane==63)GLB[c]=__expf(g);
+    if(lane==63)__hip_atomic_store(GLB+c,__expf(g),__ATOMIC_RELAXED,__HIP_MEMORY_SCOPE_AGENT);
   }
   DN_BAR();
   {
@@ -748,7 +754,7 @@
         for(int r=0;r<16;++r){ const int j=32*ta+crow(r,0)+4*hi; o_[r]=(j<=i)?acc[r]*__expf(gi-GC[j]):0.f; }
         #pragma unroll
         for(int s=0;s<2;++s){ u32x4 w; w.x=cvtpk(o_[8*s],o_[8*s+1]); w.y=cvtpk(o_[8*s+2],o_[8*s+3]); w.z=cvtpk(o_[8*s+4],o_[8*s+5]); w.w=cvtpk(o_[8*s+6],o_[8*s+7]);
-          *(u32x4*)(rec+REC_AI+((tb*4+2*ta+s)*64+lane)*16)=w; }
+          st16_wt(rec+REC_AI+((tb*4+2*ta+s)*64+lane)*16,w); }
       }
     } else {
       if(wid==6){
@@ -756,7 +762,7 @@
         for(int f=0;f<16;++f){ const int i2=f>>3,ks=f&7,pos=32*i2+r32; const float e=EG[pos];
           const u32x2v lo=*(const LAS u32x2v*)(lds+P_QI+((2*ks)*64+pos)*16+8*hi), hi2=*(const LAS u32x2v*)(lds+P_QI+((2*ks+1)*64+pos)*16+8*hi);
           u32x4 w; w.x=cvtpk(bflo(lo.x)*e,bfhi(lo.x)*e); w.y=cvtpk(bflo(lo.y)*e,bfhi(lo.y)*e); w.z=cvtpk(bflo(hi2.x)*e,bfhi(hi2.x)*e); w.w=cvtpk(bflo(hi2.y)*e,bfhi(hi2.y)*e);
-          *(u32x4*)(rec+REC_QD+(f*64+lane)*16)=w; }
+          st16_wt(rec+REC_QD+(f*64+lane)*16,w); }
       } else {
         #pragma unroll 2
         for(int f=0;f<16;++f){ const int t=f>>2,ks=f&3,dk=32*t+r32; const LAS unsigned short*kp=(const LAS unsigned short*)(lds+P_KI+(dk>>3)*1024+(dk&7)*2);
@@ -764,7 +770,7 @@
           #pragma unroll
           for(int j=0;j<8;++j){ const int pos=16*ks+8*(j>>2)+4*hi+(j&3); x[j]=__uint_as_float(((unsigned)kp[pos*8])<<16)*EKD[pos]; }
           u32x4 w; w.x=cvtpk(x[0],x[1]); w.y=cvtpk(x[2],x[3]); w.z=cvtpk(x[4],x[5]); w.w=cvtpk(x[6],x[7]);
-          *(u32x4*)(rec+REC_KT+(f*64+lane)*16)=w; }
+          st16_wt(rec+REC_KT+(f*64+lane)*16,w); }
       }
     }
   }
@@ -801,8 +807,7 @@
         const int dv=col,c4=dv>>5,r32=dv&31;
         #pragma unroll
         for(int bb=0;bb<4;++bb){ const int i2=bb>>1,rh=bb&1,hi2=g&1;
-          const uint2 w=make_uint2(cvtpk(Y[bb][0],Y[bb][1]),cvtpk(Y[bb][2],Y[bb][3]));
-          *(uint2*)(rec+REC_U+((((c4*2+i2)*2+rh)*64+hi2*32+r32)*8+4*(g>>1))*2)=w; }
+          st8_wt(rec+REC_U+((((c4*2+i2)*2+rh)*64+hi2*32+r32)*8+4*(g>>1))*2,cvtpk(Y[bb][0],Y[bb][1]),cvtpk(Y[bb][2],Y[bb][3])); }
       } else {
         const int kt=ct-8;
         #pragma unroll
@@ -811,85 +816,152 @@
           #pragma unroll
           for(int r=0;r<4;++r) zt=DN_MFMA4(Y[bb][r],(cl==4*g+r)?-1.0f:0.0f,zt);
           const int pos=16*bb+cl,i2=pos>>5,r32=pos&31,hi2=g&1;
-          const uint2 w=make_uint2(cvtpk(zt[0],zt[1]),cvtpk(zt[2],zt[3]));
-          *(uint2*)(rec+REC_NW+(((i2*8+kt)*64+hi2*32+r32)*8+4*(g>>1))*2)=w; }
+          st8_wt(rec+REC_NW+(((i2*8+kt)*64+hi2*32+r32)*8+4*(g>>1))*2,cvtpk(zt[0],zt[1]),cvtpk(zt[2],zt[3])); }
       }
     }
   }
   DN_BAR();
+  if(threadIdx.x==0)__hip_atomic_store(flags+c,1u,__ATOMIC_RELAXED,__HIP_MEMORY_SCOPE_AGENT);
+  CBAR_LDS();
 }
 
 __device__ __forceinline__ void glds16(const void*gsrc,unsigned lds_dst){unsigned keep;
   asm volatile("s_mov_b32 %0, m0\n\ts_mov_b32 m0, %2\n\ts_nop 0\n\tglobal_load_lds_dwordx4 %1, off\n\ts_mov_b32 m0, %0":"=&s"(keep):"v"(gsrc),"s"(lds_dst):"memory");}
+__device__ __forceinline__ void glds4(const void*gsrc,unsigned lds_dst){unsigned keep;
+  asm volatile("s_mov_b32 %0, m0\n\ts_mov_b32 m0, %2\n\ts_nop 0\n\tglobal_load_lds_dword %1, off\n\ts_mov_b32 m0, %0":"=&s"(keep):"v"(gsrc),"s"(lds_dst):"memory");}
 __device__ __forceinline__ bf16x8 pack8(const f32x16&x,int s){ u32x4 p; p.x=cvtpk(x[8*s],x[8*s+1]); p.y=cvtpk(x[8*s+2],x[8*s+3]); p.z=cvtpk(x[8*s+4],x[8*s+5]); p.w=cvtpk(x[8*s+6],x[8*s+7]); return __builtin_bit_cast(bf16x8,p); }
 
-__device__ __forceinline__ void scan_head(int bh,const unsigned char*REC,const float*GLB,float*OD,char*shm){
+__device__ __forceinline__ void scan_wait_batch(const unsigned*rdy,int bh,int m0){
+  if((threadIdx.x>>6)==4){
+    const int l_=threadIdx.x&63; unsigned sp=0u;
+    for(;;){ unsigned ok=1u; if(l_<16)ok=__hip_atomic_load(rdy+bh*128+m0+l_,__ATOMIC_RELAXED,__HIP_MEMORY_SCOPE_AGENT);
+      if(__all(ok!=0u))break; __builtin_amdgcn_s_sleep(8); if(++sp>(1u<<17))break; }
+    __builtin_amdgcn_fence(__ATOMIC_ACQUIRE,"agent"); asm volatile("s_waitcnt vmcnt(0)":::"memory");
+  }
+  CBAR_LDS();
+}
+constexpr int SC_RING=2*REC_U, SC_STG=SC_RING, STG_LD=80, SC_SSQ=SC_STG+4*64*STG_LD, SC_DNW=SC_SSQ+2*4*64*4, SC_TCH=SC_DNW+512, SC_END=SC_TCH+1024;
+static_assert(SC_END<=160*1024-1024,"scan LDS");
+__device__ __forceinline__ void scan_head(int bh,const unsigned char*REC,const float*GLB,const float*dnw,const bf16_t*ZD,bf16_t*Y,const unsigned*rdy,char*shm,int flags){
   const int tid=threadIdx.x; int lane=tid&63; asm volatile("":"+v"(lane));
   const int wid=__builtin_amdgcn_readfirstlane(tid>>6);
   const int b=bh>>2,h=bh&3;
   const unsigned lds0=(unsigned)(uintptr_t)shm;
   const LAS unsigned char*ldsb=(const LAS unsigned char*)shm;
   const unsigned char*recb=REC+(size_t)bh*128*REC_BYTES;
+  if(tid<128)((LAS float*)(ldsb+SC_DNW))[tid]=dnw[tid];
+  scan_wait_batch(rdy,bh,0);
   if(wid>=4){
     const int lw=wid-4;
     #define DN_FILL(nn,bufoff) do{ const unsigned char*src_=recb+(size_t)(nn)*REC_BYTES+lane*16; \
-      _Pragma("unroll") for(int p=0;p<18;++p) glds16(src_+(lw+4*p)*1024,(unsigned)__builtin_amdgcn_readfirstlane(lds0+(bufoff)+(lw+4*p)*1024)); }while(0)
-    DN_FILL(0,0);
+      _Pragma("unroll") for(int p=0;p<14;++p) glds16(src_+(lw+4*p)*1024,(unsigned)__builtin_amdgcn_readfirstlane(lds0+(bufoff)+(lw+4*p)*1024)); }while(0)
+    if(!(flags&4)){ DN_FILL(0,0); }
     DN_BAR();
     for(int n=0;n<128;++n){
-      if(n+1<128){ DN_FILL(n+1,((n+1)&1)*REC_BYTES); }
+      if(((n+1)&15)==0&&n+1<128)scan_wait_batch(rdy,bh,n+1);
+      if(n+1<128&&!(flags&4)){ DN_FILL(n+1,((n+1)&1)*REC_U); }
       DN_BAR();
     }
     #undef DN_FILL
+  } else if(flags&8){
+    asm volatile("s_waitcnt lgkmcnt(0)\n\ts_barrier":::"memory");
+    for(int n=0;n<128;++n){ if(((n+1)&15)==0&&n+1<128)scan_wait_batch(rdy,bh,n+1); asm volatile("s_waitcnt lgkmcnt(0)\n\ts_barrier":::"memory"); }
   } else {
     const int c4=wid,r32=lane&31,hi=lane>>5;
     f32x16 S[4];
     #pragma unroll
     for(int t=0;t<4;++t)S[t]=f32x16{};
-    float*odp=OD+((size_t)b*SEQ)*AW+h*128+32*c4+r32;
-    float gl_next=GLB[bh*128];
+    f32x16 ao[2]; ao[0]=f32x16{}; ao[1]=f32x16{};
+    LAS unsigned char*stg=(LAS unsigned char*)(ldsb+SC_STG)+c4*64*STG_LD;
+    LAS float*ssq=(LAS float*)(ldsb+SC_SSQ);
+    const LAS float*dnl=(const LAS float*)(ldsb+SC_DNW)+32*c4+4*hi;
+    const size_t tokb=(size_t)b*SEQ;
+    const int rrow=lane>>2,rch=lane&3;
+    const bf16_t*zdp=ZD+(tokb+rrow)*AW+h*128+32*c4+8*rch; bf16_t*yp=Y+(tokb+rrow)*DM+512+h*128+32*c4+8*rch;
+    const unsigned char*up=recb+REC_U+(size_t)(c4*4)*1024+lane*16;
+    u32x4 un[4],zn[4];
+    #pragma unroll
+    for(int q=0;q<4;++q){ un[q]=*(const u32x4*)(up+q*1024); zn[q]=*(const u32x4*)(zdp+(size_t)(16*q)*AW); }
+    float gl_next=__hip_atomic_load(GLB+bh*128,__ATOMIC_RELAXED,__HIP_MEMORY_SCOPE_AGENT);
     asm volatile("s_waitcnt lgkmcnt(0)\n\ts_barrier":::"memory");
-    for(int n=0;n<128;++n){
-      const LAS unsigned char*rb=ldsb+(n&1)*REC_BYTES+lane*16;
-      const float gl=gl_next; gl_next=GLB[bh*128+((n+1)&127)];
-      bf16x8 Sb[4][2];
+    for(int n=0;n<=128;++n){
+      if(n>0){
+        const LAS float*sq=ssq+((n-1)&1)*256;
+        #pragma unroll
+        for(int i2=0;i2<2;++i2){
+          const int pos=32*i2+r32;
+          const float tot=(sq[pos]+sq[64+pos])+(sq[128+pos]+sq[192+pos]);
+          const float rs=1.0f/sqrtf(tot*(1.0f/128.0f)+EPS);
+          #pragma unroll
+          for(int rq=0;rq<4;++rq){ const f32x4 w4=*(const LAS f32x4*)(dnl+8*rq);
+            const unsigned lo=cvtpk(ao[i2][4*rq]*rs*w4[0],ao[i2][4*rq+1]*rs*w4[1]), hi_=cvtpk(ao[i2][4*rq+2]*rs*w4[2],ao[i2][4*rq+3]*rs*w4[3]);
+            *(LAS u32x2v*)(stg+pos*STG_LD+(8*rq+4*hi)*2)=(u32x2v){lo,hi_}; }
+        }
+        #pragma unroll
+        for(int it=0;it<4;++it){
+          const u32x4 v=*(const LAS u32x4*)(stg+(16*it+rrow)*STG_LD+rch*16); const u32x4 z=zn[it]; u32x4 w;
+          #pragma unroll
+          for(int e=0;e<4;++e) w[e]=cvtpk(bflo(v[e])*bflo(z[e]),bfhi(v[e])*bfhi(z[e]));
+          *(u32x4*)(yp+(size_t)((n-1)*CH+16*it)*DM)=w;
+        }
+      }
+      if(n==128)break;
+      if(((n+1)&15)==0&&n+1<128)scan_wait_batch(rdy,bh,n+1);
+      const LAS unsigned char*rb=ldsb+(n&1)*REC_U+lane*16;
+      const float gl=gl_next; gl_next=__hip_atomic_load(GLB+bh*128+((n+1)&127),__ATOMIC_RELAXED,__HIP_MEMORY_SCOPE_AGENT);
+      f32x16 av[2];
       #pragma unroll
-      for(int t=0;t<4;++t){ Sb[t][0]=pack8(S[t],0); Sb[t][1]=pack8(S[t],1); }
+      for(int i2=0;i2<2;++i2)
+        #pragma unroll
+        for(int rh=0;rh<2;++rh){ const u32x4 u=un[i2*2+rh];
+          #pragma unroll
+          for(int q=0;q<4;++q){ av[i2][8*rh+2*q]=bflo(u[q]); av[i2][8*rh+2*q+1]=bfhi(u[q]); } }
+      { const unsigned char*upn=up+(size_t)((n+1)&127)*REC_BYTES;
+        #pragma unroll
+        for(int q=0;q<4;++q){ un[q]=*(const u32x4*)(upn+q*1024); zn[q]=*(const u32x4*)(zdp+(size_t)(n*CH+16*q)*AW); } }
+      ao[0]=f32x16{}; ao[1]=f32x16{};
+      #define FR(off) (*(const LAS bf16x8*)(rb+(off)))
+      #define LDA(B,ks) do{ B[0]=FR(REC_NW+(ks)*1024); B[1]=FR(REC_QD+(ks)*1024); B[2]=FR(REC_NW+(8+(ks))*1024); B[3]=FR(REC_QD+(8+(ks))*1024); }while(0)
+      #define MMA(B,ks) do{ const bf16x8 sb_=pack8(S[(ks)>>1],(ks)&1); av[0]=DN_MFMA32(B[0],sb_,av[0]); ao[0]=DN_MFMA32(sb_,B[1],ao[0]); av[1]=DN_MFMA32(B[2],sb_,av[1]); ao[1]=DN_MFMA32(sb_,B[3],ao[1]); }while(0)
+      #define SB0() __builtin_amdgcn_sched_barrier(0)
+      bf16x8 fa[4],fb[4];
+      LDA(fa,0); SB0();
+      LDA(fb,1); SB0(); MMA(fa,0); SB0();
+      LDA(fa,2); SB0(); MMA(fb,1); SB0();
+      LDA(fb,3); SB0(); MMA(fa,2); SB0();
+      LDA(fa,4); SB0(); MMA(fb,3); SB0();
+      LDA(fb,5); SB0(); MMA(fa,4); SB0();
+      LDA(fa,6); SB0(); MMA(fb,5); SB0();
+      LDA(fb,7); SB0(); MMA(fa,6); SB0();
+      fa[0]=FR(REC_AI+0*1024); fa[1]=FR(REC_AI+1*1024); fa[2]=FR(REC_AI+4*1024); fa[3]=FR(REC_AI+5*1024); SB0();
+      MMA(fb,7); SB0();
       #pragma unroll
       for(int t=0;t<4;++t)S[t]=S[t]*gl;
-      f32x16 av[2],ao[2];
-      #pragma unroll
-      for(int i2=0;i2<2;++i2){
-        #pragma unroll
-        for(int rh=0;rh<2;++rh){ const u32x4 u=*(const LAS u32x4*)(rb+REC_U+(((c4*2+i2)*2+rh)*64)*16);
-          #pragma unroll
-          for(int q=0;q<4;++q){ av[i2][8*rh+2*q]=bflo(u[q]); av[i2][8*rh+2*q+1]=bfhi(u[q]); } }
-        ao[i2]=f32x16{};
-      }
-      #pragma unroll
-      for(int i2=0;i2<2;++i2)
-        #pragma unroll
-        for(int ks=0;ks<8;++ks){ const bf16x8 a=*(const LAS bf16x8*)(rb+REC_NW+(i2*8+ks)*1024); av[i2]=DN_MFMA32(a,Sb[ks>>1][ks&1],av[i2]); }
-      #pragma unroll
-      for(int i2=0;i2<2;++i2)
-        #pragma unroll
-        for(int ks=0;ks<8;++ks){ const bf16x8 a=*(const LAS bf16x8*)(rb+REC_QD+(i2*8+ks)*1024); ao[i2]=DN_MFMA32(a,Sb[ks>>1][ks&1],ao[i2]); }
       bf16x8 vb[2][2];
       #pragma unroll
       for(int i2=0;i2<2;++i2){ vb[i2][0]=pack8(av[i2],0); vb[i2][1]=pack8(av[i2],1); }
+      SB0();
+      fb[0]=FR(REC_AI+6*1024); fb[1]=FR(REC_AI+7*1024); fb[2]=FR(REC_KT+0*1024); fb[3]=FR(REC_KT+1*1024); SB0();
+      ao[0]=DN_MFMA32(vb[0][0],fa[0],ao[0]); ao[0]=DN_MFMA32(vb[0][1],fa[1],ao[0]); ao[1]=DN_MFMA32(vb[0][0],fa[2],ao[1]); ao[1]=DN_MFMA32(vb[0][1],fa[3],ao[1]); SB0();
+      fa[0]=FR(REC_KT+2*1024); fa[1]=FR(REC_KT+3*1024); fa[2]=FR(REC_KT+4*1024); fa[3]=FR(REC_KT+5*1024); SB0();
+      ao[1]=DN_MFMA32(vb[1][0],fb[0],ao[1]); ao[1]=DN_MFMA32(vb[1][1],fb[1],ao[1]); S[0]=DN_MFMA32(fb[2],vb[0][0],S[0]); S[0]=DN_MFMA32(fb[3],vb[0][1],S[0]); SB0();
+      fb[0]=FR(REC_KT+6*1024); fb[1]=FR(REC_KT+7*1024); fb[2]=FR(REC_KT+8*1024); fb[3]=FR(REC_KT+9*1024); SB0();
+      S[0]=DN_MFMA32(fa[0],vb[1][0],S[0]); S[0]=DN_MFMA32(fa[1],vb[1][1],S[0]); S[1]=DN_MFMA32(fa[2],vb[0][0],S[1]); S[1]=DN_MFMA32(fa[3],vb[0][1],S[1]); SB0();
+      fa[0]=FR(REC_KT+10*1024); fa[1]=FR(REC_KT+11*1024); fa[2]=FR(REC_KT+12*1024); fa[3]=FR(REC_KT+13*1024); SB0();
+      S[1]=DN_MFMA32(fb[0],vb[1][0],S[1]); S[1]=DN_MFMA32(fb[1],vb[1][1],S[1]); S[2]=DN_MFMA32(fb[2],vb[0][0],S[2]); S[2]=DN_MFMA32(fb[3],vb[0][1],S[2]); SB0();
+      fb[0]=FR(REC_KT+14*1024); fb[1]=FR(REC_KT+15*1024); SB0();
+      S[2]=DN_MFMA32(fa[0],vb[1][0],S[2]); S[2]=DN_MFMA32(fa[1],vb[1][1],S[2]); S[3]=DN_MFMA32(fa[2],vb[0][0],S[3]); S[3]=DN_MFMA32(fa[3],vb[0][1],S[3]); SB0();
+      S[3]=DN_MFMA32(fb[0],vb[1][0],S[3]); S[3]=DN_MFMA32(fb[1],vb[1][1],S[3]); SB0();
+      #undef FR
+      #undef LDA
+      #undef MMA
+      #undef SB0
       #pragma unroll
-      for(int i2=0;i2<2;++i2)
-        #pragma unroll
-        for(int ks=0;ks<4;++ks){ if((ks>>1)<=i2){ const bf16x8 a=*(const LAS bf16x8*)(rb+REC_AI+(i2*4+ks)*1024); ao[i2]=DN_MFMA32(a,vb[ks>>1][ks&1],ao[i2]); } }
-      #pragma unroll
-      for(int t=0;t<4;++t)
-        #pragma unroll
-        for(int ks=0;ks<4;++ks){ const bf16x8 a=*(const LAS bf16x8*)(rb+REC_KT+(t*4+ks)*1024); S[t]=DN_MFMA32(a,vb[ks>>1][ks&1],S[t]); }
-      float*op=odp+(size_t)(n*CH+4*hi)*AW;
-      #pragma unroll
-      for(int i2=0;i2<2;++i2)
-        #pragma unroll
-        for(int r=0;r<16;++r) op[(size_t)(32*i2+crow(r,0))*AW]=ao[i2][r];
+      for(int i2=0;i2<2;++i2){ float p=0.f;
+        #pragma unroll
+        for(int r=0;r<16;++r)p+=ao[i2][r]*ao[i2][r];
+        p+=__shfl_xor(p,32);
+        if(hi==0)ssq[(n&1)*256+c4*64+32*i2+r32]=p; }
       asm volatile("s_waitcnt lgkmcnt(0)\n\ts_barrier":::"memory");
     }
   }
@@ -908,7 +980,9 @@
 __device__ __forceinline__ int crow(int r,int hi){return (r&3)+8*(r>>2)+4*hi;}
 #define SBAR() __builtin_amdgcn_sched_barrier(0)
 constexpr int NSLOT=3, SLOTB=8192;
-constexpr int LDS_K=0, LDS_V=NSLOT*SLOTB, LDS_WS=2*NSLOT*SLOTB, LDS_OST=LDS_WS+NW*64*4, LDS_TB=LDS_OST+NW*4096, LDS_UNIT=LDS_TB+512, LDS_BYTES=LDS_UNIT+64;
+constexpr int NKT=4, LDS_K=0, LDS_V=NKT*SLOTB, LDS_WS=2*NKT*SLOTB, WSW=1024, LDS_OST=LDS_WS+NW*WSW, LDS_TB=LDS_OST+NW*4096, LDS_UNIT=LDS_TB+512, LDS_PFX=LDS_UNIT+64, LDS_BYTES=LDS_PFX+8*132*4;
+struct AB { int dbg; const bf16*QA; const bf16*KA; const bf16*VA; const float*KMEAN; const float*rel_bias; const bf16*ZA; bf16*Y; unsigned*SEL; unsigned short*LIST; unsigned*CNT; bf16*OP; float*LP; unsigned*qctl; };
+constexpr int LISTCAP=8192, PREVCAP=256;
 constexpr float NEGBIG=-1.0e30f;
 __device__ __forceinline__ void glds16(const void*gsrc,unsigned lds_dst){unsigned keep;
   asm volatile("s_mov_b32 %0, m0\n\ts_mov_b32 m0, %2\n\ts_nop 0\n\tglobal_load_lds_dwordx4 %1, off\n\ts_mov_b32 m0, %0":"=&s"(keep):"v"(gsrc),"s"(lds_dst):"memory");}
@@ -959,69 +1033,81 @@
     p0[r]=d0<0?NEGBIG:p0[r]+b0; p1[r]=d1<0?NEGBIG:p1[r]+b1; if((r&3)==3)SBAR(); }
 }
 
-__device__ __forceinline__ void moba_unit(int bh,int qb,const bf16*QA,const bf16*__restrict__ KA,const bf16*__restrict__ VA,const float*KMEAN,const float*rel_bias,const float*qnw,const float*knw,
-                                          const bf16*ZA,bf16*Y,char*shm){
+
+__device__ __forceinline__ unsigned gate_select(const float*KMEAN,int bh,int qb,const bf16x8*qr,int r32,int hi){
+  f32x16 gt=f32x16{};
+  const float*km=KMEAN+((size_t)bh*32+r32)*64+hi*8;
+  #pragma unroll
+  for(int d0=0;d0<4;++d0){ const f32x4 ka=*(const f32x4*)(km+d0*16), kb_=*(const f32x4*)(km+d0*16+4);
+    u32x4 w; w.x=cvtpk_s(ka[0],ka[1]); w.y=cvtpk_s(ka[2],ka[3]); w.z=cvtpk_s(kb_[0],kb_[1]); w.w=cvtpk_s(kb_[2],kb_[3]);
+    gt=__builtin_amdgcn_mfma_f32_32x32x16_bf16(__builtin_bit_cast(bf16x8,w),qr[d0],gt,0,0,0); }
+  float a1=-INFINITY,a2=-INFINITY,a3=-INFINITY;
+  const int qbh=qb-4*hi;
+  #pragma unroll
+  for(int r=0;r<16;++r){ float x=gt[r]; if(crow(r,0)>=qbh)x=-INFINITY; gt[r]=x;
+    const float t_=fminf(a1,x); a1=fmaxf(a1,x); const float u_=fminf(a2,t_); a2=fmaxf(a2,t_); a3=fmaxf(a3,u_); }
+  const float b1=__shfl_xor(a1,32),b2=__shfl_xor(a2,32),b3=__shfl_xor(a3,32);
+  const float th=fmaxf(fmaxf(a3,b3),fmaxf(fminf(a2,b1),fminf(a1,b2)));
+  unsigned m_=0u;
+  #pragma unroll
+  for(int r=0;r<16;++r){ if(gt[r]>=th&&gt[r]>-INFINITY)m_|=1u<<crow(r,0); }
+  m_<<=4*hi;
+  return m_|(unsigned)__shfl_xor((int)m_,32);
+}
+__device__ __forceinline__ void route_item(int bh,int qb,const AB&A){
   const int tid=threadIdx.x; int lane=tid&63; asm volatile("":"+v"(lane));
   const int r32=lane&31,hi=lane>>5; const int wid=__builtin_amdgcn_readfirstlane(tid>>6);
-  const int b=bh>>3,h=bh&7; const int q0=qb*QB;
-  const bf16*Qw=QA+((size_t)bh*SEQ+q0+wid*QBLK)*PITCH;
-  const bf16*Kh=KA+(size_t)bh*SEQ*PITCH,*Vh=VA+(size_t)bh*SEQ*PITCH;
+  const int s=qb*QB+wid*QBLK+r32;
+  const bf16*Qw=A.QA+((size_t)bh*SEQ+s)*PITCH;
+  bf16x8 qr[4];
+  #pragma unroll
+  for(int d0=0;d0<4;++d0)qr[d0]=*reinterpret_cast<const bf16x8*>(&Qw[d0*16+hi*8]);
+  const unsigned selmask=gate_select(A.KMEAN,bh,qb,qr,r32,hi);
+  if(hi==0)__hip_atomic_store(A.SEL+(size_t)bh*SEQ+s,selmask,__ATOMIC_RELAXED,__HIP_MEMORY_SCOPE_AGENT);
+  const unsigned rb=(qb>=1&&hi==0)?(selmask&((1u<<qb)-1u)):0u;
+  if(qb>=1){
+    unsigned mymask=0u;
+    for(int j=0;j<qb;++j){ const unsigned bal=(unsigned)__ballot((rb>>j)&1u); if(lane==j)mymask=bal; }
+    unsigned base=0u;
+    if(mymask)base=__hip_atomic_fetch_add(A.CNT+((lane==qb-1)?1024:0)+bh*32+lane,(unsigned)__popc(mymask),__ATOMIC_RELAXED,__HIP_MEMORY_SCOPE_AGENT);
+    unsigned rbt=rb;
+    #pragma unroll
+    for(int k=0;k<3;++k){
+      const int jj=rbt?(__ffs((int)rbt)-1):0; const bool act=rbt!=0u; rbt&=rbt-1u;
+      const unsigned mj=(unsigned)__shfl((int)mymask,jj), bj=(unsigned)__shfl((int)base,jj);
+      if(act){ const unsigned pos=bj+(unsigned)__popc(mj&((1u<<r32)-1u)); const bool prev=(jj==qb-1);
+        if(pos<(unsigned)(prev?PREVCAP:LISTCAP-PREVCAP)){ unsigned short*dst_=A.LIST+((size_t)bh*32+jj)*LISTCAP+(prev?LISTCAP-PREVCAP:0)+pos; const unsigned val_=(unsigned)(s|(k<<13));
+          asm volatile("global_store_short %0, %1, off sc1"::"v"(dst_),"v"(val_):"memory"); } }
+    }
+  }
+}
+template<int KIND> __device__ __forceinline__ void attn_group(int bh,int j,unsigned gi,unsigned cnt,const unsigned short*list,const AB&A,char*shm){
+  const int tid=threadIdx.x; int lane=tid&63; asm volatile("":"+v"(lane));
+  const int r32=lane&31,hi=lane>>5; const int wid=__builtin_amdgcn_readfirstlane(tid>>6);
+  const int b=bh>>3,h=bh&7;
   const unsigned lds0=(unsigned)(uintptr_t)shm;
-  float*tb=(float*)(shm+LDS_TB);
-  const bf16*ksrc=Kh+(long)lane*PITCH+wid*8;
-  const bf16*vsrc=Vh+(long)(16*(wid&3)+(lane>>2))*PITCH+(wid>>2)*32+(lane&3)*8;
-  const unsigned kdst=lds0+LDS_K+wid*1024, vdst=lds0+LDS_V+wid*1024;
-  #define DMA_K(t,slot) glds16(ksrc+(long)(t)*KVBLK*PITCH,(unsigned)__builtin_amdgcn_readfirstlane(kdst+(slot)))
-  #define DMA_V(t,slot) glds16(vsrc+(long)(t)*KVBLK*PITCH,(unsigned)__builtin_amdgcn_readfirstlane(vdst+(slot)))
+  const float*tb=(const float*)(shm+LDS_TB);
+  unsigned entry=0u; int srow;
+  if(KIND<2){ const unsigned idx=32u*gi+r32; entry=list[idx<cnt?idx:0u]; srow=(int)(entry&8191u); }
+  else srow=256*j+32*(int)gi+r32;
+  const bf16*Qw=A.QA+((size_t)bh*SEQ+srow)*PITCH;
   const int vb0=(int)(lds0+LDS_V)+((lane>>4)&1)*32+(lane&3)*8+(4*hi+((lane&15)>>2))*64;
   const char*Kbase=shm+LDS_K; bf16x8 kf[8];
   const lds_cptr shm3=(lds_cptr)shm; const lds_cptr kp0=shm3+LDS_K+hi*1024+r32*16; const lds_cptr vp0=shm3+LDS_V+((lane>>4)&1)*32+(lane&3)*8+(4*hi+((lane&15)>>2))*64;
-  const int NT=(q0+QB)/KVBLK;
-  DMA_K(0,0);DMA_V(0,0);DMA_K(1,SLOTB);
+  constexpr int NT=4;
   bf16x8 qr[4];
   #pragma unroll
-  for(int d0=0;d0<4;++d0)qr[d0]=*reinterpret_cast<const bf16x8*>(&Qw[(long)r32*PITCH+d0*16+hi*8]);
-  const float L2E=1.4426950408889634f;
-  if(tid<128) tb[tid]=(rel_bias[t5_bucket_dev(tid)*8+h]-rel_bias[31*8+h])*L2E;
-  unsigned selmask;
-  { f32x16 gt=f32x16{};
-    const float*km=KMEAN+((size_t)bh*32+r32)*64+hi*8;
-    #pragma unroll
-    for(int d0=0;d0<4;++d0){ const f32x4 ka=*(const f32x4*)(km+d0*16), kb_=*(const f32x4*)(km+d0*16+4);
-      u32x4 w; w.x=cvtpk_s(ka[0],ka[1]); w.y=cvtpk_s(ka[2],ka[3]); w.z=cvtpk_s(kb_[0],kb_[1]); w.w=cvtpk_s(kb_[2],kb_[3]);
-      gt=__builtin_amdgcn_mfma_f32_32x32x16_bf16(__builtin_bit_cast(bf16x8,w),qr[d0],gt,0,0,0); }
-    float a1=-INFINITY,a2=-INFINITY,a3=-INFINITY;
-    const int qbh=qb-4*hi;
-    #pragma unroll
-    for(int r=0;r<16;++r){ float x=gt[r]; if(crow(r,0)>=qbh)x=-INFINITY; gt[r]=x;
-      const float t_=fminf(a1,x); a1=fmaxf(a1,x); const float u_=fminf(a2,t_); a2=fmaxf(a2,t_); a3=fmaxf(a3,u_); }
-    const float b1=__shfl_xor(a1,32),b2=__shfl_xor(a2,32),b3=__shfl_xor(a3,32);
-    const float th=fmaxf(fmaxf(a3,b3),fmaxf(fminf(a2,b1),fminf(a1,b2)));
-    unsigned m_=0u;
-    #pragma unroll
-    for(int r=0;r<16;++r){ if(gt[r]>=th&&gt[r]>-INFINITY)m_|=1u<<crow(r,0); }
-    m_<<=4*hi;
-    selmask=m_|(unsigned)__shfl_xor((int)m_,32);
-  }
+  for(int d0=0;d0<4;++d0)qr[d0]=*reinterpret_cast<const bf16x8*>(&Qw[d0*16+hi*8]);
   float l_reg=0.f;f32x16 o[2];o[0]=f32x16{};o[1]=f32x16{};
-  const int qpos=q0+wid*QBLK+r32;
-  #define MSK(tt) (((((tt)>>2)==qb)||((selmask>>((tt)>>2))&1u))?0xffffffffu:0u)
-  #define BANDFIX(P0,P1,t) do{ if((t)>=NT-6){ bandfix(P0,P1,(t),qpos,hi,tb); } }while(0)
+  const int qpos=srow;
+  #define BANDFIX(P0,P1,t) do{ if(KIND==2||(KIND==1&&(t)>=2)){ bandfix(P0,P1,4*j+(t),qpos,hi,tb); } }while(0)
   f32x16 pA0,pA1,pB0,pB1;
-  int sl_prev=0,sl_cur=0,sl_next=SLOTB;
-  #define ROT() do{sl_prev=sl_cur;sl_cur=sl_next;sl_next=(sl_next==(NSLOT-1)*SLOTB)?0:sl_next+SLOTB;}while(0)
-  DMA_K(2,2*SLOTB);
-  WAIT_BAR(3);
   qkt(pA0,pA1,Kbase,qr,r32,hi);asm volatile("s_nop 15\n\ts_nop 7":"+v"(pA0),"+v"(pA1));BANDFIX(pA0,pA1,0);
   _Pragma("unroll") for(int r=0;r<16;++r)pA0[r]=__builtin_amdgcn_exp2f(pA0[r]);
   _Pragma("unroll") for(int r=0;r<16;++r)pA1[r]=__builtin_amdgcn_exp2f(pA1[r]);
-  WAIT_BAR(0);
-  DMA_K(3,0);DMA_V(1,SLOTB);
-  ROT();
-  kload8(kf,kp0+sl_cur);
-  WAIT_BAR(2);
+  kload8(kf,kp0+SLOTB);
   s16x4 vlo[8],vhi[8]; u32x4 pw0,pw1,pw2,pw3;
-  #define PKW(P,B) (cvtpk_s(P[B],P[B+1])&mk_)
+  #define PKW(P,B) cvtpk_s(P[B],P[B+1])
   #define PAF(k) __builtin_bit_cast(bf16x8,pw##k)
   #define VFR(i) (bf16x8){vlo[i][0],vlo[i][1],vlo[i][2],vlo[i][3],vhi[i][0],vhi[i][1],vhi[i][2],vhi[i][3]}
   #define PIN(x) asm volatile("":"+v"(x))
@@ -1029,9 +1115,9 @@
   #define EX(v) __builtin_amdgcn_exp2f(v)
   #define GAPB(MF,X,B) do{ MF; X[B]=EX(X[B]); X[B+1]=EX(X[B+1]); X[B+2]=EX(X[B+2]); X[B+3]=EX(X[B+3]); PIN(X); SBAR(); }while(0)
   #define VRD(i) do{ vlo[i]=vtr(vp_+(((i)>>2)*4096+((i)&3)*1024)); vhi[i]=vtr(vp_+(((i)>>2)*4096+((i)&3)*1024+512)); }while(0)
-  #define KRD(G,j) do{ if(G){ kload2(kf,kp0+sl_next,j); SBAR(); } }while(0)
-  #define STEP(C0,C1,P0,P1,t,GK,GV,GL) do{ SBAR(); \
-    const lds_cptr vp_=vp0+sl_prev; const unsigned mk_=MSK((t)-1); const f32x16 zc_=f32x16{}; \
+  #define KRD(G,jj) do{ if(G){ kload2(kf,kp0+((t_)+1)*SLOTB,jj); SBAR(); } }while(0)
+  #define STEP(C0,C1,P0,P1,t,GL) do{ SBAR(); constexpr int t_=(t); \
+    const lds_cptr vp_=vp0+(t_-1)*SLOTB; const f32x16 zc_=f32x16{}; \
     VRD(0); SBAR(); float sacc=(P0[0]+P0[1]); \
     GAPA(C0=__builtin_amdgcn_mfma_f32_32x32x16_bf16(kf[0],qr[0],zc_,0,0,0), P0[2],P0[3],P0[4],P0[5],     pw0[0]=PKW(P0,0), pw0[1]=PKW(P0,2), pw0); \
     VRD(4); SBAR(); GAPA(C1=__builtin_amdgcn_mfma_f32_32x32x16_bf16(kf[1],qr[0],zc_,0,0,0), P0[6],P0[7],P0[8],P0[9],     pw0[2]=PKW(P0,4), pw0[3]=PKW(P0,6), pw0); \
@@ -1041,9 +1127,8 @@
     VRD(6); SBAR(); GAPA(C1=__builtin_amdgcn_mfma_f32_32x32x16_bf16(kf[5],qr[2],C1,0,0,0),   P1[6],P1[7],P1[8],P1[9],     pw2[2]=PKW(P1,4), pw2[3]=PKW(P1,6), pw2); \
     VRD(3); SBAR(); GAPA(C0=__builtin_amdgcn_mfma_f32_32x32x16_bf16(kf[6],qr[3],C0,0,0,0),   P1[10],P1[11],P1[12],P1[13], pw3[0]=PKW(P1,8), pw3[1]=PKW(P1,10), pw3); \
     VRD(7); SBAR(); GAPA(C1=__builtin_amdgcn_mfma_f32_32x32x16_bf16(kf[7],qr[3],C1,0,0,0),   P1[14],P1[15],0.f,0.f,       pw3[2]=PKW(P1,12),pw3[3]=PKW(P1,14), pw3); \
-    l_reg+=__uint_as_float(__float_as_uint(sacc)&mk_); \
-    if(GK){DMA_K((t)+3,sl_cur);} if(GV){DMA_V((t)+1,sl_next);} \
-    BANDFIX(C0,C1,t); \
+    l_reg+=sacc; \
+    BANDFIX(C0,C1,t_); \
     SBAR(); \
     GAPB(o[0]=__builtin_amdgcn_mfma_f32_32x32x16_bf16(PAF(0),VFR(0),o[0],0,0,0), C0,0); \
     GAPB(o[1]=__builtin_amdgcn_mfma_f32_32x32x16_bf16(PAF(0),VFR(4),o[1],0,0,0), C0,4); \
@@ -1054,24 +1139,12 @@
     GAPB(o[0]=__builtin_amdgcn_mfma_f32_32x32x16_bf16(PAF(3),VFR(3),o[0],0,0,0), C1,8); \
     GAPB(o[1]=__builtin_amdgcn_mfma_f32_32x32x16_bf16(PAF(3),VFR(7),o[1],0,0,0), C1,12); \
     }while(0)
-  int t=1;
-  #undef BANDFIX
-  #define BANDFIX(P0,P1,t) do{}while(0)
-  for(;t+7<NT;t+=2){
-    STEP(pB0,pB1,pA0,pA1,t,true,true,true);     WAIT_BAR(2); ROT();
-    STEP(pA0,pA1,pB0,pB1,t+1,true,true,true);   WAIT_BAR(2); ROT();
-  }
-  #undef BANDFIX
-  #define BANDFIX(P0,P1,t) do{ if((t)>=NT-6){ bandfix(P0,P1,(t),qpos,hi,tb); } }while(0)
-  #define ENDW(tt) do{ if((tt)+3<NT){WAIT_BAR(2);} else if((tt)+2<NT){WAIT_BAR(1);} else {WAIT_BAR(0);} }while(0)
-  for(;t+1<NT;t+=2){
-    STEP(pB0,pB1,pA0,pA1,t,(t+3<NT),(t+1<NT),(t+1<NT));       ENDW(t);   ROT();
-    STEP(pA0,pA1,pB0,pB1,t+1,(t+4<NT),(t+2<NT),(t+2<NT));     ENDW(t+1); ROT();
-  }
-  STEP(pB0,pB1,pA0,pA1,NT-1,false,false,false);
-  { const unsigned mk_=0xffffffffu; float sacc=pB0[0]+pB0[1]; _Pragma("unroll") for(int r=2;r<16;++r)sacc+=pB0[r]; _Pragma("unroll") for(int r=0;r<16;++r)sacc+=pB1[r]; l_reg+=sacc;
+  STEP(pB0,pB1,pA0,pA1,1,true);
+  STEP(pA0,pA1,pB0,pB1,2,true);
+  STEP(pB0,pB1,pA0,pA1,3,false);
+  { float sacc=pB0[0]+pB0[1]; _Pragma("unroll") for(int r=2;r<16;++r)sacc+=pB0[r]; _Pragma("unroll") for(int r=0;r<16;++r)sacc+=pB1[r]; l_reg+=sacc;
     pw0=(u32x4){PKW(pB0,0),PKW(pB0,2),PKW(pB0,4),PKW(pB0,6)};pw1=(u32x4){PKW(pB0,8),PKW(pB0,10),PKW(pB0,12),PKW(pB0,14)};pw2=(u32x4){PKW(pB1,0),PKW(pB1,2),PKW(pB1,4),PKW(pB1,6)};pw3=(u32x4){PKW(pB1,8),PKW(pB1,10),PKW(pB1,12),PKW(pB1,14)};
-    SBAR(); pv(o,vb0+sl_cur,PAF(0),PAF(1),PAF(2),PAF(3)); }
+    SBAR(); pv(o,vb0+(NT-1)*SLOTB,PAF(0),PAF(1),PAF(2),PAF(3)); }
   #undef PKW
   #undef PAF
   #undef VFR
@@ -1082,17 +1155,28 @@
   #undef VRD
   #undef KRD
   #undef STEP
-  #undef ENDW
   #undef BANDFIX
-  #undef MSK
   l_reg+=__shfl_xor(l_reg,32);
   int lane2=threadIdx.x&63; asm volatile("":"+v"(lane2));
   const int r32e=lane2&31,hie=lane2>>5;
-  float*wsf=(float*)(shm+LDS_WS)+wid*64;
-  if(hie==0)wsf[32+r32e]=l_reg;asm volatile("s_waitcnt lgkmcnt(0)":::"memory");
+  float*wsr=(float*)(shm+LDS_WS)+wid*(WSW/4);
+  if(KIND<2){
+    if(hie==0){ wsr[r32e*8]=__builtin_amdgcn_rcpf(l_reg); wsr[r32e*8+1]=l_reg; ((unsigned*)wsr)[r32e*8+2]=entry; }
+  } else {
+    if(hie==0){
+      const unsigned selmask=A.SEL[(size_t)bh*SEQ+srow];
+      const unsigned rbits=(j>=1)?(selmask&((1u<<j)-1u)):0u; const int nr=__popc(rbits);
+      const float*lp=A.LP+((size_t)bh*SEQ+srow)*3; float lk[3]; float lt=l_reg;
+      #pragma unroll
+      for(int k=0;k<3;++k){ const float t_=lp[k]; lk[k]=(k<nr)?t_:0.f; lt+=lk[k]; }
+      const float inv=1.0f/lt;
+      wsr[r32e*8]=inv; wsr[r32e*8+1]=lk[0]*inv; wsr[r32e*8+2]=lk[1]*inv; wsr[r32e*8+3]=lk[2]*inv; ((int*)wsr)[r32e*8+4]=nr;
+    }
+  }
+  asm volatile("s_waitcnt lgkmcnt(0)":::"memory");
   float rli[16];
   #pragma unroll
-  for(int r=0;r<16;++r)rli[r]=__builtin_amdgcn_rcpf(wsf[32+crow(r,0)+4*hie]);
+  for(int r=0;r<16;++r)rli[r]=wsr[(crow(r,0)+4*hie)*8];
   { bf16*stg=(bf16*)(shm+LDS_OST)+wid*2048;
     bf16*stgw=stg+(4*hie)*64+r32e;
     #pragma unroll
@@ -1100,36 +1184,89 @@
       #pragma unroll
       for(int d0=0;d0<2;++d0)stgw[crow(r,0)*64+d0*32]=f2bf(o[d0][r]*rli[r]);}
     asm volatile("s_waitcnt lgkmcnt(0)":::"memory");
-    const size_t tok0=(size_t)b*SEQ+q0+wid*QBLK;
     #pragma unroll
     for(int i=0;i<4;++i){const int row=i*8+(lane2>>3),ch=lane2&7; const u32x4 v=*(const u32x4*)(stg+row*64+ch*8);
-      const u32x4 z=*(const u32x4*)(ZA+(tok0+row)*512+h*64+ch*8); u32x4 w;
-      #pragma unroll
-      for(int e=0;e<4;++e){ const float lo_=__uint_as_float(v[e]<<16)*__uint_as_float(z[e]<<16), hi_=__uint_as_float(v[e]&0xffff0000u)*__uint_as_float(z[e]&0xffff0000u); w[e]=cvtpk_s(lo_,hi_); }
-      *(u32x4*)(Y+(tok0+row)*1024+h*64+ch*8)=w; } }
-  asm volatile("s_waitcnt lgkmcnt(0)\n\ts_barrier":::"memory");
-  #undef DMA_K
-  #undef DMA_V
-  #undef ROT
-}
-__device__ __forceinline__ void moba_phase(char*lds,const Ptrs&P,unsigned*qctl){
+      if(KIND<2){
+        const unsigned e_=((const unsigned*)wsr)[row*8+2]; const unsigned idx=32u*gi+row;
+        if(idx<cnt){ const size_t slot=((size_t)bh*SEQ+(e_&8191u))*3+(e_>>13);
+          bf16*dst=A.OP+slot*64+ch*8;
+          asm volatile("global_store_dwordx4 %0, %1, off sc1\n\ts_nop 1"::"v"(dst),"v"(v):"memory");
+          if(ch==0)__hip_atomic_store(A.LP+slot,wsr[row*8+1],__ATOMIC_RELAXED,__HIP_MEMORY_SCOPE_AGENT); }
+      } else {
+        const size_t rowg=(size_t)bh*SEQ+256*j+32*gi+row; const size_t tok=(size_t)b*SEQ+256*j+32*gi+row; const int nr=((const int*)wsr)[row*8+4];
+        float a8[8];
+        #pragma unroll
+        for(int e=0;e<4;++e){ a8[2*e]=__uint_as_float(v[e]<<16); a8[2*e+1]=__uint_as_float(v[e]&0xffff0000u); }
+        const bf16*op=A.OP+(rowg*3)*64+ch*8;
+        u32x4 pk[3];
+        #pragma unroll
+        for(int k=0;k<3;++k) pk[k]=*(const u32x4*)(op+k*64);
+        #pragma unroll
+        for(int k=0;k<3;++k){ const float f=wsr[row*8+1+k]; const u32x4 p=(k<nr)?pk[k]:(u32x4){0u,0u,0u,0u};
+          #pragma unroll
+          for(int e=0;e<4;++e){ a8[2*e]+=f*__uint_as_float(p[e]<<16); a8[2*e+1]+=f*__uint_as_float(p[e]&0xffff0000u); } }
+        const u32x4 z=*(const u32x4*)(A.ZA+tok*512+h*64+ch*8); u32x4 w;
+        #pragma unroll
+        for(int e=0;e<4;++e) w[e]=cvtpk_s(a8[2*e]*__uint_as_float(z[e]<<16),a8[2*e+1]*__uint_as_float(z[e]&0xffff0000u));
+        *(u32x4*)(A.Y+tok*1024+h*64+ch*8)=w;
+      } } }
+  asm volatile("s_waitcnt lgkmcnt(0)":::"memory");
+}
+template<bool OWN> __device__ __forceinline__ void kv_unit(int bh,int j,const AB&A,char*shm){
+  const int tid=threadIdx.x; int lane=tid&63; asm volatile("":"+v"(lane));
+  const int wid=__builtin_amdgcn_readfirstlane(tid>>6); const int h=bh&7;
+  const unsigned lds0=(unsigned)(uintptr_t)shm;
+  const bf16*Kh=A.KA+((size_t)bh*SEQ+(size_t)j*256)*PITCH,*Vh=A.VA+((size_t)bh*SEQ+(size_t)j*256)*PITCH;
+  const bf16*ksrc=Kh+(long)lane*PITCH+wid*8;
+  const bf16*vsrc=Vh+(long)(16*(wid&3)+(lane>>2))*PITCH+(wid>>2)*32+(lane&3)*8;
+  const unsigned kdst=lds0+LDS_K+wid*1024, vdst=lds0+LDS_V+wid*1024;
+  #pragma unroll
+  for(int t=0;t<NKT;++t){ glds16(ksrc+(long)t*KVBLK*PITCH,(unsigned)__builtin_amdgcn_readfirstlane(kdst+t*SLOTB)); glds16(vsrc+(long)t*KVBLK*PITCH,(unsigned)__builtin_amdgcn_readfirstlane(vdst+t*SLOTB)); }
+  float*tb=(float*)(shm+LDS_TB);
+  if(tid<128) tb[tid]=(A.rel_bias[t5_bucket_dev(tid)*8+h]-A.rel_bias[31*8+h])*1.4426950408889634f;
+  asm volatile("s_waitcnt vmcnt(0) lgkmcnt(0)\n\ts_barrier":::"memory");
+  if((A.dbg&1)||(OWN&&(A.dbg&2))||(!OWN&&(A.dbg&4))){}
+  else if(OWN){ attn_group<2>(bh,j,(unsigned)wid,256u,nullptr,A,shm); }
+  else {
+    const unsigned short*lst=A.LIST+((size_t)bh*32+j)*LISTCAP;
+    const unsigned cf=A.CNT[bh*32+j], cp=A.CNT[1024+bh*32+j];
+    const unsigned nf=cf<(unsigned)(LISTCAP-PREVCAP)?cf:(unsigned)(LISTCAP-PREVCAP), np=cp<(unsigned)PREVCAP?cp:(unsigned)PREVCAP;
+    const unsigned gp=(np+31u)>>5, gf=(nf+31u)>>5;
+    for(unsigned gi=wid;gi<gp+gf;gi+=NW){
+      if(gi<gp) attn_group<1>(bh,j,gi,np,lst+(LISTCAP-PREVCAP),A,shm);
+      else attn_group<0>(bh,j,gi-gp,nf,lst,A,shm);
+    }
+  }
+  asm volatile("s_waitcnt vmcnt(0) lgkmcnt(0)\n\ts_barrier":::"memory");
+  if(!OWN&&threadIdx.x==0)__hip_atomic_fetch_add(A.qctl+512+64*(bh&7),1u,__ATOMIC_RELAXED,__HIP_MEMORY_SCOPE_AGENT);
+}
+__device__ __forceinline__ void moba_phase(char*lds,const AB&A){
   const int tid=threadIdx.x; volatile unsigned*uw=(volatile unsigned*)(lds+LDS_UNIT);
-  const unsigned x0=xb_xcc_id()&7u;
+  const unsigned x0=xb_xcc_id()&7u; unsigned acquired=0u;
   for(unsigned qi=0;qi<8u;){
     const unsigned x=(x0+qi)&7u;
-    if(tid==0){ const unsigned k=__hip_atomic_fetch_add(qctl+64*x,1u,__ATOMIC_RELAXED,__HIP_MEMORY_SCOPE_AGENT); uw[0]=k; }
+    if(tid==0){ const unsigned k=__hip_atomic_fetch_add(A.qctl+64*x,1u,__ATOMIC_RELAXED,__HIP_MEMORY_SCOPE_AGENT); uw[0]=k; }
     asm volatile("s_waitcnt vmcnt(0) lgkmcnt(0)\n\ts_barrier":::"memory");
     const unsigned k=uw[0];
     asm volatile("s_waitcnt lgkmcnt(0)\n\ts_barrier":::"memory");
-    if(k>=128u){ ++qi; continue; }
-    const int qb=31-(int)(k>>2), bh=(int)x+8*(int)(k&3u);
-    moba_unit(bh,qb,P.QA,P.KA,P.VA,P.KMEAN,P.rel_bias,P.qnw,P.knw,P.ZA,P.Y,lds);
+    constexpr unsigned T=124u;
+    if(k<T){ kv_unit<false>((int)x+8*(int)(k&3u),(int)(k>>2),A,lds); }
+    else {
+      const unsigned ko=k-T;
+      if(ko>=128u){ ++qi; continue; }
+      if(!((acquired>>x)&1u)){
+        if(tid<64){ unsigned sp=0u; while(__builtin_amdgcn_readfirstlane(__hip_atomic_load(A.qctl+512+64*x,__ATOMIC_RELAXED,__HIP_MEMORY_SCOPE_AGENT))<T){ __builtin_amdgcn_s_sleep(2); if(++sp>(1u<<19))break; }
+          __builtin_amdgcn_fence(__ATOMIC_ACQUIRE,"agent"); asm volatile("s_waitcnt vmcnt(0)":::"memory"); }
+        asm volatile("s_waitcnt lgkmcnt(0)\n\ts_barrier":::"memory");
+        acquired|=1u<<x; }
+      kv_unit<true>((int)x+8*(int)(ko&3u),31-(int)(ko>>2),A,lds);
+    }
   }
 }
 #undef SBAR
 #undef WAIT_BAR
 }
-constexpr int CW_AQ = 8192;
+constexpr int CW_AQ = 16384, CW_CNT = 20480, CW_RT = 22592, CW_GQ = 22656, CW_FLAGS = 24576;
 __device__ __forceinline__ void p0_phase(const Ptrs& P, LAS unsigned char* lds, int tid, int G) {
     const int lane = tid & 63, wave = tid >> 6;
     LAS float* scr = (LAS float*)lds;
@@ -1188,7 +1325,7 @@
     __syncthreads();
 }
 
-struct Args { const float* in[11]; float* out; unsigned char* ws; int ph_lo, ph_hi; };
+struct Args { const float* in[11]; float* out; unsigned char* ws; int ph_lo, ph_hi, qoff, li; };
 __global__ void __launch_bounds__(NWAVES * 64, 2) mega(Args args) {
     extern __shared__ __attribute__((aligned(16))) unsigned char lds_raw[];
     LAS unsigned char* lds = (LAS unsigned char*)lds_raw;
@@ -1200,7 +1337,7 @@
     volatile LAS unsigned* MISC = (volatile LAS unsigned*)(lds + MISC_OFF);
     for (int u = tid; u < (LDS_BYTES - LDSCTL_OFF) / 4; u += NWAVES * 64) ((LAS unsigned*)(lds + LDSCTL_OFF))[u] = 0u;
     __syncthreads();
-    XcdBarrier bar = xcd_barrier_post(P.ctl + CW_BAR, MISC + 8);
+    XcdBarrier bar = xcd_barrier_post(P.ctl + CW_BAR + args.li * XCD_BAR_WORDS, MISC + 8);
     const int lo = args.ph_lo, hi = args.ph_hi;
 #define IN(k) (lo <= (k) && (k) < hi)
 #define BOTH(k) (IN(k) && IN((k) + 1))
@@ -1212,26 +1349,37 @@
         if (BOTH(1)) xcd_barrier(bar);
     }
     if (IN(2)) {
-        for (int c = blockIdx.x; c < 2048; c += G) dn::prep_chunk(c, P.QKVD, P.conv_w, P.BETA, P.GDEC, P.REC + (size_t)c * dn::REC_BYTES, P.GLB, lds);
-        if (BOTH(2)) xcd_barrier(bar);
-    }
-    if (IN(3)) {
-        if (blockIdx.x < 16) dn::scan_head((int)blockIdx.x, P.REC, P.GLB, P.OD, (char*)lds_raw);
-        moba::moba_phase((char*)lds_raw, P, P.ctl + CW_AQ);
-        if (BOTH(3)) xcd_barrier(bar);
-    }
-    if (IN(4)) {
-        const int lane = tid & 63, wave = tid >> 6;
-        const float w0 = P.dnw[lane], w1 = P.dnw[64 + lane];
-        for (int it = blockIdx.x * NWAVES + wave; it < MTOK * DH; it += G * NWAVES) {
-            const int row = it >> 2, hh = it & 3;
-            const float a0 = P.OD[(size_t)row * AW + hh * 128 + lane], a1 = P.OD[(size_t)row * AW + hh * 128 + 64 + lane];
-            const float ss = wave_sum(a0 * a0 + a1 * a1);
-            const float rs = 1.0f / sqrtf(ss * (1.0f / 128.0f) + EPS);
-            P.Y[(size_t)row * DM + 512 + hh * 128 + lane] = f2bf(a0 * rs * w0 * bf2f(P.ZD[(size_t)row * AW + hh * 128 + lane]));
-            P.Y[(size_t)row * DM + 512 + hh * 128 + 64 + lane] = f2bf(a1 * rs * w1 * bf2f(P.ZD[(size_t)row * AW + hh * 128 + 64 + lane]));
+        const int dq = args.qoff;
+        const moba::AB A{(dq >> 4) & 7, P.QA, P.KA, P.VA, P.KMEAN, P.rel_bias, P.ZA, P.Y, P.SEL, P.LIST, P.ctl + CW_CNT, P.OPART, P.LP, P.ctl + CW_AQ + (dq & ~255)};
+        if (blockIdx.x < 16) {
+            if (!(dq & 1)) dn::scan_head((int)blockIdx.x, P.REC, P.GLB, P.dnw, P.ZD, (dq & 12) ? (bf16_t*)P.out : P.Y, P.ctl + CW_FLAGS, (char*)lds_raw, dq & 12);
+        } else if (!(dq & 128)) {
+            volatile LAS unsigned* qw = MISC + 16;
+            for (;;) {
+                if (tid == 0) { const unsigned k = __hip_atomic_fetch_add(P.ctl + CW_GQ, 1u, __ATOMIC_RELAXED, __HIP_MEMORY_SCOPE_AGENT); qw[0] = k; }
+                CBAR_ALL();
+                const unsigned k = (unsigned)__builtin_amdgcn_readfirstlane((int)qw[0]);
+                CBAR_LDS();
+                if (k >= 3072u) break;
+                if (k < 1024u) {
+                    moba::route_item((int)(k >> 5), (int)(k & 31u), A);
+                    CBAR_ALL();
+                    if (tid == 0) __hip_atomic_fetch_add(P.ctl + CW_RT, 1u, __ATOMIC_RELAXED, __HIP_MEMORY_SCOPE_AGENT);
+                    CBAR_LDS();
+                } else {
+                    const unsigned cq = k - 1024u; const int c = (int)(cq & 15u) * 128 + (int)(cq >> 4);
+                    dn::prep_chunk(c, P.QKVD, P.conv_w, P.BETA, P.GDEC, P.REC + (size_t)c * dn::REC_BYTES, P.GLB, P.ctl + CW_FLAGS, lds);
+                }
+            }
         }
-        if (BOTH(4)) xcd_barrier(bar);
+        if (!(dq & 2)) {
+            if (tid < 64) { unsigned sp = 0u;
+                while (__builtin_amdgcn_readfirstlane(__hip_atomic_load(P.ctl + CW_RT, __ATOMIC_RELAXED, __HIP_MEMORY_SCOPE_AGENT)) < 1024u) { __builtin_amdgcn_s_sleep(8); if (++sp > (1u << 17)) break; }
+                __builtin_amdgcn_fence(__ATOMIC_ACQUIRE, "agent"); asm volatile("s_waitcnt vmcnt(0)" ::: "memory"); }
+            CBAR_LDS();
+            moba::moba_phase((char*)lds_raw, A);
+        }
+        if (IN(5)) xcd_barrier(bar);
     }
     if (IN(5)) {
         pg8::Gemm g{P.Y, P.WT2, MTOK, DM, DM}; pg8::StaticOrder S; S.init(MTOK, DM, G, (int)blockIdx.x);
@@ -1258,6 +1406,18 @@
     Args a{};
     for (int i = 0; i < 11; ++i) a.in[i] = (const float*)d_in[i];
     a.out = (float*)d_out; a.ws = ws;
+#ifndef DUPF
+#define DUPF 0
+#endif
+#ifndef DUPP
     a.ph_lo = 0; a.ph_hi = 6;
     hipLaunchKernelGGL(mega, dim3(grid), dim3(NWAVES * 64), LDS_BYTES, stream, a);
-}
+#else
+    a.ph_lo = 0; a.ph_hi = DUPP + 1;
+    hipLaunchKernelGGL(mega, dim3(grid), dim3(NWAVES * 64), LDS_BYTES, stream, a);
+    a.ph_lo = DUPP; a.ph_hi = DUPP + 1; a.qoff = 1024 + 128 + DUPF; a.li = 1;
+    hipLaunchKernelGGL(mega, dim3(grid), dim3(NWAVES * 64), LDS_BYTES, stream, a);
+    if (DUPP < 5) { a.ph_lo = DUPP + 1; a.ph_hi = 6; a.qoff = 0; a.li = 2;
+    hipLaunchKernelGGL(mega, dim3(grid), dim3(NWAVES * 64), LDS_BYTES, stream, a); }
+#endif
+}
```
